# Kernel optimization log

Hardware: AMD Instinct MI355X
Metric: run time of the kernel (lower is better)

## Reference

```python
"""Hybrid diffusion / flow-matching backbone: one inference step.

Two groups of requests share the same DEPTH-layer trunk weights.
 (i)  context pass: x_prompt (BATCH, SEQ, D_MODEL) context tokens, modulated by the
      learned constant c_ctx, read only context tokens (no position, no window).
 (ii) denoising step: x_sample (DEC_BATCH, DEC_SEQ, D_MODEL) latent tokens on a grid
      (row = t // GRID_W, col = t % GRID_W), modulated by c (DEC_BATCH, D_MODEL); they read
      all latent tokens plus the cached context tensors of PAST_LEN context tokens.

Each layer: adaLN (shift, scale, gate from SiLU(cond)) -> RMSNorm -> one combined input
projection feeding three parallel mixers (A: bidirectional RG-LRU with centred width-4
depthwise conv and GeLU gate branch; B: GQA with per-head RMS-normed q/k and 2-D axial
rotary, swept in 128-query blocks; C: windowed GQA (+-128 tokens) with per-head sink logit,
banded blocks) -> per-branch projection to D_MODEL -> per-channel sigmoid branch gates ->
one output projection -> gated residual; then adaLN -> RMSNorm -> ConvFFN (gated MLP with a
centred width-3 depthwise conv on the gate half before GeLU) -> gated residual.
Final RMSNorm on both streams.

Cache / state inputs (leading dim DEC_BATCH):
  cache_kb  (DEC_BATCH, DEPTH, PAST_LEN, KV_HEADS_B, HEAD_DIM)  mixer B context keys (RMS-normed)
  cache_vb  (DEC_BATCH, DEPTH, PAST_LEN, KV_HEADS_B, HEAD_DIM)  mixer B context values
  cache_kc  (DEC_BATCH, DEPTH, PAST_LEN, KV_HEADS_C, HEAD_DIM)  mixer C context keys
  cache_vc  (DEC_BATCH, DEPTH, PAST_LEN, KV_HEADS_C, HEAD_DIM)  mixer C context values
  state_lru (DEC_BATCH, DEPTH, 2, D_LRU)  final context RG-LRU state per direction (0=fwd, 1=bwd)

Returns (y_prompt, y_sample, new_kb, new_vb, new_kc, new_vc, new_lru):
  y_prompt (BATCH, SEQ, D_MODEL), y_sample (DEC_BATCH, DEC_SEQ, D_MODEL),
  new_kb / new_vb (BATCH, DEPTH, SEQ, KV_HEADS_B, HEAD_DIM),
  new_kc / new_vc (BATCH, DEPTH, SEQ, KV_HEADS_C, HEAD_DIM),
  new_lru (BATCH, DEPTH, 2, D_LRU).
"""
import jax
import jax.numpy as jnp
from jax import lax
import numpy as np

D_MODEL = 1024
BATCH = 32
SEQ = 256
DEPTH = 2
DEC_BATCH = 2
DEC_SEQ = 4096
PAST_LEN = 256

GRID_W = 64
D_LRU = 1024
LRU_BLOCKS = 8
LRU_BLOCK = D_LRU // LRU_BLOCKS
LRU_CONV_W = 4
LRU_CONV_PAD_L = 2
LRU_C = 8.0
HEAD_DIM = 64
HEADS_B = 8
KV_HEADS_B = 2
HEADS_C = 8
KV_HEADS_C = 2
D_QB = HEADS_B * HEAD_DIM
D_KVB = KV_HEADS_B * HEAD_DIM
D_QC = HEADS_C * HEAD_DIM
D_KVC = KV_HEADS_C * HEAD_DIM
WINDOW = 128
Q_BLOCK = 128
D_FF = 2816
FFN_CONV_W = 3
FFN_CONV_PAD_L = 1
ROPE_THETA = 10000.0
NORM_EPS = 1e-6
NEG_INF = -1e30
IN_SIZES = (D_LRU, D_LRU, D_QB, D_KVB, D_KVB, D_QC, D_KVC, D_KVC, D_MODEL, D_MODEL, D_MODEL)
D_IN = sum(IN_SIZES)


def rmsnorm(x, g):
    xf = x.astype(jnp.float32)
    y = xf * lax.rsqrt(jnp.mean(xf * xf, axis=-1, keepdims=True) + NORM_EPS)
    return (y * g.astype(jnp.float32)).astype(x.dtype)


def adaln_params(cond, w_mod, b_mod):
    m = jax.nn.silu(cond) @ w_mod + b_mod
    return [t[:, None, :] for t in jnp.split(m, 6, axis=-1)]


def modulate(x, g, shift, scale):
    return rmsnorm(x, g) * (1 + scale) + shift


def split_in(z):
    idx = np.cumsum(np.array(IN_SIZES))[:-1].tolist()
    return jnp.split(z, idx, axis=-1)


def dwconv(x, w, b, pad_left):
    k_w = w.shape[0]
    s = x.shape[1]
    xp = jnp.pad(x, ((0, 0), (pad_left, k_w - 1 - pad_left), (0, 0)))
    y = xp[:, 0:s] * w[0] + b
    for k in range(1, k_w):
        y = y + xp[:, k:k + s] * w[k]
    return y


def _rotate(x, pos):
    nf = x.shape[-1] // 2
    inv = ROPE_THETA ** (-jnp.arange(nf, dtype=jnp.float32) / nf)
    ang = pos.astype(jnp.float32)[:, None] * inv[None, :]
    cos = jnp.cos(ang)[None, :, None, :]
    sin = jnp.sin(ang)[None, :, None, :]
    x1, x2 = x[..., :nf], x[..., nf:]
    return jnp.concatenate([x1 * cos - x2 * sin, x1 * sin + x2 * cos], axis=-1)


def axial_rope(x):
    s = x.shape[1]
    rows = s // GRID_W
    row, col = jnp.meshgrid(jnp.arange(rows), jnp.arange(GRID_W), indexing="ij")
    xf = x.astype(jnp.float32)
    half = x.shape[-1] // 2
    y = jnp.concatenate([_rotate(xf[..., :half], row.reshape(-1)),
                         _rotate(xf[..., half:], col.reshape(-1))], axis=-1)
    return y.astype(x.dtype)


def rglru(x, wa, ba, wx, bx, lam, h0, reverse):
    b, s, c = x.shape
    xb = x.reshape(b, s, LRU_BLOCKS, LRU_BLOCK)
    r = jax.nn.sigmoid(jnp.einsum("bsnc,ncd->bsnd", xb, wa).reshape(b, s, c) + ba)
    i = jax.nn.sigmoid(jnp.einsum("bsnc,ncd->bsnd", xb, wx).reshape(b, s, c) + bx)
    log_a = -LRU_C * r.astype(jnp.float32) * jax.nn.softplus(-lam.astype(jnp.float32))
    a = jnp.exp(log_a)
    u = jnp.sqrt(-jnp.expm1(2.0 * log_a)) * (i * x).astype(jnp.float32)

    def step(h, au):
        a_t, u_t = au
        h = a_t * h + u_t
        return h, h

    h_last, hs = lax.scan(step, h0.astype(jnp.float32),
                          (a.transpose(1, 0, 2), u.transpose(1, 0, 2)), reverse=reverse)
    return hs.transpose(1, 0, 2).astype(x.dtype), h_last


def gqa_blocked(q, k, v, sink=None):
    b, s, hq, hd = q.shape
    hkv = k.shape[2]
    g = hq // hkv
    nb = s // Q_BLOCK
    qb = q.reshape(b, nb, Q_BLOCK, hkv, g, hd).transpose(1, 0, 2, 3, 4, 5)
    scale = hd ** -0.5

    def block(qblk):
        sc = jnp.einsum("bqkgd,blkd->bkgql", qblk, k,
                        preferred_element_type=jnp.float32) * scale
        if sink is None:
            p = jax.nn.softmax(sc, axis=-1)
        else:
            sk = jnp.broadcast_to(sink.astype(jnp.float32).reshape(1, hkv, g, 1, 1),
                                  sc.shape[:-1] + (1,))
            p = jax.nn.softmax(jnp.concatenate([sc, sk], axis=-1), axis=-1)[..., :-1]
        return jnp.einsum("bkgql,blkd->bqkgd", p.astype(v.dtype), v)

    o = lax.map(block, qb)
    return o.transpose(1, 0, 2, 3, 4, 5).reshape(b, s, hq * hd)


def window_attn_latent(q, k, v, k_ctx, v_ctx, sink):
    b, s, hq, hd = q.shape
    hkv = k.shape[2]
    g = hq // hkv
    nb = s // WINDOW
    pad = ((0, 0), (WINDOW, WINDOW), (0, 0), (0, 0))
    kp = jnp.pad(k, pad).reshape(b, nb + 2, WINDOW, hkv, hd)
    vp = jnp.pad(v, pad).reshape(b, nb + 2, WINDOW, hkv, hd)
    k_band = jnp.concatenate([kp[:, :-2], kp[:, 1:-1], kp[:, 2:]], axis=2)
    v_band = jnp.concatenate([vp[:, :-2], vp[:, 1:-1], vp[:, 2:]], axis=2)
    qb = q.reshape(b, nb, WINDOW, hkv, g, hd)
    scale = hd ** -0.5
    s_lat = jnp.einsum("bnqkgd,bnlkd->bnkgql", qb, k_band,
                       preferred_element_type=jnp.float32) * scale
    blk = jnp.arange(nb)[:, None, None] * WINDOW
    q_abs = blk + jnp.arange(WINDOW)[None, :, None]
    k_abs = blk + jnp.arange(3 * WINDOW)[None, None, :] - WINDOW
    valid = (jnp.abs(q_abs - k_abs) <= WINDOW) & (k_abs >= 0) & (k_abs < s)
    s_lat = jnp.where(valid[None, :, None, None], s_lat, NEG_INF)
    s_ctx = jnp.einsum("bnqkgd,blkd->bnkgql", qb, k_ctx,
                       preferred_element_type=jnp.float32) * scale
    sk = jnp.broadcast_to(sink.astype(jnp.float32).reshape(1, 1, hkv, g, 1, 1),
                          s_ctx.shape[:-1] + (1,))
    p = jax.nn.softmax(jnp.concatenate([s_lat, s_ctx, sk], axis=-1), axis=-1)
    p_lat = p[..., :3 * WINDOW].astype(v.dtype)
    p_ctx = p[..., 3 * WINDOW:-1].astype(v.dtype)
    o = (jnp.einsum("bnkgql,bnlkd->bnqkgd", p_lat, v_band)
         + jnp.einsum("bnkgql,blkd->bnqkgd", p_ctx, v_ctx))
    return o.reshape(b, s, hq * hd)


def token_mixers(h, lp, ctx):
    b, s, _ = h.shape
    xa, ya, qb, kb, vb, qc, kc, vc, ga, gb, gc = split_in(h @ lp["w_in"])
    is_ctx = ctx is None
    xconv = dwconv(xa, lp["lru_conv_w"], lp["lru_conv_b"], LRU_CONV_PAD_L)
    h0 = jnp.zeros((b, 2, D_LRU), jnp.float32) if is_ctx else ctx["state"]
    h_f, last_f = rglru(xconv, lp["lru_wa"][0], lp["lru_ba"][0], lp["lru_wx"][0],
                        lp["lru_bx"][0], lp["lru_lam"][0], h0[:, 0], reverse=False)
    h_b, last_b = rglru(xconv, lp["lru_wa"][1], lp["lru_ba"][1], lp["lru_wx"][1],
                        lp["lru_bx"][1], lp["lru_lam"][1], h0[:, 1], reverse=True)
    o_a = (h_f + h_b) * jax.nn.gelu(ya)
    qb = rmsnorm(qb.reshape(b, s, HEADS_B, HEAD_DIM), lp["qnorm_g"])
    kb = rmsnorm(kb.reshape(b, s, KV_HEADS_B, HEAD_DIM), lp["knorm_g"])
    vb = vb.reshape(b, s, KV_HEADS_B, HEAD_DIM)
    qc = qc.reshape(b, s, HEADS_C, HEAD_DIM)
    kc = kc.reshape(b, s, KV_HEADS_C, HEAD_DIM)
    vc = vc.reshape(b, s, KV_HEADS_C, HEAD_DIM)
    if is_ctx:
        o_b = gqa_blocked(qb, kb, vb)
        o_c = gqa_blocked(qc, kc, vc, lp["sink_c"])
    else:
        o_b = gqa_blocked(axial_rope(qb),
                          jnp.concatenate([ctx["kb"], axial_rope(kb)], axis=1),
                          jnp.concatenate([ctx["vb"], vb], axis=1))
        o_c = window_attn_latent(axial_rope(qc), axial_rope(kc), vc,
                                 ctx["kc"], ctx["vc"], lp["sink_c"])
    merged = (jax.nn.sigmoid(ga) * (o_a @ lp["w_oa"])
              + jax.nn.sigmoid(gb) * (o_b @ lp["w_ob"])
              + jax.nn.sigmoid(gc) * (o_c @ lp["w_oc"]))
    out = merged @ lp["w_out"]
    if is_ctx:
        return out, (kb, vb, kc, vc, jnp.stack([last_f, last_b], axis=1))
    return out, None


def conv_ffn(h, lp):
    gate, val = jnp.split(h @ lp["w_up"], 2, axis=-1)
    gate = dwconv(gate, lp["ffn_conv_w"], lp["ffn_conv_b"], FFN_CONV_PAD_L)
    return (jax.nn.gelu(gate) * val) @ lp["w_down"]


def layer(x, cond, lp, ctx):
    sh1, sc1, g1, sh2, sc2, g2 = adaln_params(cond, lp["w_mod"], lp["b_mod"])
    mix, ctx_out = token_mixers(modulate(x, lp["norm1_g"], sh1, sc1), lp, ctx)
    x = x + g1 * mix
    x = x + g2 * conv_ffn(modulate(x, lp["norm2_g"], sh2, sc2), lp)
    return x, ctx_out


def setup_inputs(seed: int = 0) -> dict:
    key = jax.random.key(seed)
    ks = jax.random.split(key, 40)

    def nrm(k, shape, scale):
        return jax.random.normal(k, shape, jnp.float32) * scale

    a0 = jax.random.uniform(ks[20], (DEPTH, 2, D_LRU), jnp.float32, 0.9, 0.999)
    return {
        "x_prompt": nrm(ks[0], (BATCH, SEQ, D_MODEL), 1.0),
        "x_sample": nrm(ks[1], (DEC_BATCH, DEC_SEQ, D_MODEL), 1.0),
        "c": nrm(ks[2], (DEC_BATCH, D_MODEL), 1.0),
        "cache_kb": nrm(ks[3], (DEC_BATCH, DEPTH, PAST_LEN, KV_HEADS_B, HEAD_DIM), 1.0),
        "cache_vb": nrm(ks[4], (DEC_BATCH, DEPTH, PAST_LEN, KV_HEADS_B, HEAD_DIM), 1.0),
        "cache_kc": nrm(ks[5], (DEC_BATCH, DEPTH, PAST_LEN, KV_HEADS_C, HEAD_DIM), 1.0),
        "cache_vc": nrm(ks[6], (DEC_BATCH, DEPTH, PAST_LEN, KV_HEADS_C, HEAD_DIM), 1.0),
        "state_lru": nrm(ks[7], (DEC_BATCH, DEPTH, 2, D_LRU), 0.5),
        "c_ctx": nrm(ks[8], (D_MODEL,), 1.0),
        "norm1_g": 1.0 + nrm(ks[9], (DEPTH, D_MODEL), 0.02),
        "norm2_g": 1.0 + nrm(ks[10], (DEPTH, D_MODEL), 0.02),
        "w_mod": nrm(ks[11], (DEPTH, D_MODEL, 6 * D_MODEL), 0.5 * D_MODEL ** -0.5),
        "b_mod": nrm(ks[12], (DEPTH, 6 * D_MODEL), 0.02),
        "w_in": nrm(ks[13], (DEPTH, D_MODEL, D_IN), D_MODEL ** -0.5),
        "lru_conv_w": nrm(ks[14], (DEPTH, LRU_CONV_W, D_LRU), LRU_CONV_W ** -0.5),
        "lru_conv_b": nrm(ks[15], (DEPTH, D_LRU), 0.02),
        "lru_wa": nrm(ks[16], (DEPTH, 2, LRU_BLOCKS, LRU_BLOCK, LRU_BLOCK), LRU_BLOCK ** -0.5),
        "lru_ba": nrm(ks[17], (DEPTH, 2, D_LRU), 0.02),
        "lru_wx": nrm(ks[18], (DEPTH, 2, LRU_BLOCKS, LRU_BLOCK, LRU_BLOCK), LRU_BLOCK ** -0.5),
        "lru_bx": nrm(ks[19], (DEPTH, 2, D_LRU), 0.02),
        "lru_lam": jnp.log(a0) - jnp.log1p(-a0),
        "qnorm_g": 1.0 + nrm(ks[21], (DEPTH, HEAD_DIM), 0.02),
        "knorm_g": 1.0 + nrm(ks[22], (DEPTH, HEAD_DIM), 0.02),
        "sink_c": nrm(ks[23], (DEPTH, HEADS_C), 0.5),
        "w_oa": nrm(ks[24], (DEPTH, D_LRU, D_MODEL), D_LRU ** -0.5),
        "w_ob": nrm(ks[25], (DEPTH, D_QB, D_MODEL), D_QB ** -0.5),
        "w_oc": nrm(ks[26], (DEPTH, D_QC, D_MODEL), D_QC ** -0.5),
        "w_out": nrm(ks[27], (DEPTH, D_MODEL, D_MODEL), D_MODEL ** -0.5),
        "w_up": nrm(ks[28], (DEPTH, D_MODEL, 2 * D_FF), D_MODEL ** -0.5),
        "ffn_conv_w": nrm(ks[29], (DEPTH, FFN_CONV_W, D_FF), FFN_CONV_W ** -0.5),
        "ffn_conv_b": nrm(ks[30], (DEPTH, D_FF), 0.02),
        "w_down": nrm(ks[31], (DEPTH, D_FF, D_MODEL), D_FF ** -0.5),
        "final_g": 1.0 + nrm(ks[32], (D_MODEL,), 0.02),
    }


def reference(x_prompt, x_sample, c, cache_kb, cache_vb, cache_kc, cache_vc, state_lru,
              c_ctx, norm1_g, norm2_g, w_mod, b_mod, w_in, lru_conv_w, lru_conv_b,
              lru_wa, lru_ba, lru_wx, lru_bx, lru_lam, qnorm_g, knorm_g, sink_c,
              w_oa, w_ob, w_oc, w_out, w_up, ffn_conv_w, ffn_conv_b, w_down, final_g):
    stacked = {
        "norm1_g": norm1_g, "norm2_g": norm2_g, "w_mod": w_mod, "b_mod": b_mod,
        "w_in": w_in, "lru_conv_w": lru_conv_w, "lru_conv_b": lru_conv_b,
        "lru_wa": lru_wa, "lru_ba": lru_ba, "lru_wx": lru_wx, "lru_bx": lru_bx,
        "lru_lam": lru_lam, "qnorm_g": qnorm_g, "knorm_g": knorm_g, "sink_c": sink_c,
        "w_oa": w_oa, "w_ob": w_ob, "w_oc": w_oc, "w_out": w_out, "w_up": w_up,
        "ffn_conv_w": ffn_conv_w, "ffn_conv_b": ffn_conv_b, "w_down": w_down,
    }
    cond_ctx = c_ctx[None, :]
    xp, xs = x_prompt, x_sample
    kbs, vbs, kcs, vcs, lrus = [], [], [], [], []
    for l in range(DEPTH):
        lp = {name: arr[l] for name, arr in stacked.items()}
        xp, (kb_l, vb_l, kc_l, vc_l, lru_l) = layer(xp, cond_ctx, lp, None)
        kbs.append(kb_l)
        vbs.append(vb_l)
        kcs.append(kc_l)
        vcs.append(vc_l)
        lrus.append(lru_l)
        cached = {"kb": cache_kb[:, l], "vb": cache_vb[:, l], "kc": cache_kc[:, l],
                  "vc": cache_vc[:, l], "state": state_lru[:, l]}
        xs, _ = layer(xs, c, lp, cached)
    y_prompt = rmsnorm(xp, final_g)
    y_sample = rmsnorm(xs, final_g)
    new_kb = jnp.stack(kbs, axis=1)
    new_vb = jnp.stack(vbs, axis=1)
    new_kc = jnp.stack(kcs, axis=1)
    new_vc = jnp.stack(vcs, axis=1)
    new_lru = jnp.stack(lrus, axis=1)
    return (y_prompt, y_sample, new_kb, new_vb, new_kc, new_vc, new_lru)
```

## Files before the change

kernel.hip:

```cpp
#include <hip/hip_runtime.h>
#include <cstdio>
#include <cstdint>
#include <cmath>

#ifndef MK_PER_PHASE
#define MK_PER_PHASE 0
#endif

#define LAS __attribute__((address_space(3)))
#define GAS __attribute__((address_space(1)))
typedef _Float16 h16;
typedef _Float16 h16x8 __attribute__((ext_vector_type(8)));
typedef _Float16 h16x4 __attribute__((ext_vector_type(4)));
typedef _Float16 h16x2 __attribute__((ext_vector_type(2)));
typedef short s16x4 __attribute__((ext_vector_type(4)));
typedef float f32x2 __attribute__((ext_vector_type(2)));
typedef float f32x4 __attribute__((ext_vector_type(4)));
typedef float f32x16 __attribute__((ext_vector_type(16)));
typedef unsigned u32x2 __attribute__((ext_vector_type(2)));
typedef unsigned u32x4 __attribute__((ext_vector_type(4)));

constexpr int DM = 1024, NTOK = 16384, NCTX = 8192, SEQ = 256, LSEQ = 4096, NB_CTX = 32, NB_LAT = 2, DEPTH = 2;
constexpr int DIN = 6656, NMAIN = 3584, NGATE = 3072, DFF = 2816, DUP = 5632, DLRU = 1024;
constexpr int C_XA = 0, C_YA = 1024, C_QB = 2048, C_KB = 2560, C_VB = 2688, C_QC = 2816, C_KC = 3328, C_VC = 3456;
constexpr float NORM_EPS = 1e-6f;
constexpr float LOG2E = 1.4426950408889634f;
constexpr float QSCALE = 0.125f * LOG2E;
constexpr size_t O_Y = 0, O_KB = 16777216, O_VB = 18874368, O_KC = 20971520, O_VC = 23068672, O_LRU = 25165824, O_END = 25296896;
constexpr size_t MiB = 1u << 20;
constexpr size_t WS_CTL = 0, CTL_ZERO_BYTES = 64 * 1024;
constexpr size_t WS_MOD = 1 * MiB;
constexpr size_t WS_ROPE = 1 * MiB + 256 * 1024;
constexpr size_t WS_AGG = 1 * MiB + 320 * 1024;
constexpr size_t WS_CACHE = 2 * MiB;
constexpr size_t WS_W = 3 * MiB;
constexpr size_t W_IN = 0, W_OA = W_IN + (size_t)DIN * DM * 2, W_OB = W_OA + (size_t)DM * 1024 * 2, W_OC = W_OB + (size_t)DM * 512 * 2,
                 W_OUT = W_OC + (size_t)DM * 512 * 2, W_UP = W_OUT + (size_t)DM * DM * 2, W_DOWN = W_UP + (size_t)DUP * DM * 2,
                 W_LRU = W_DOWN + (size_t)DM * DFF * 2, W_END = W_LRU + (size_t)2 * 2 * 8 * 128 * 128 * 2;
static_assert(W_END <= 37 * MiB, "weights region");
constexpr size_t WS_H = 40 * MiB;
constexpr size_t WS_ZU = 72 * MiB;
constexpr size_t ZU_OA = (size_t)NTOK * NMAIN * 2, ZU_OB = ZU_OA + (size_t)NTOK * 1024 * 2, ZU_OC = ZU_OB + (size_t)NTOK * 512 * 2;
constexpr size_t WS_END = WS_ZU + (size_t)NTOK * DUP * 2;
static_assert(WS_END == 248 * MiB, "ws map");

__device__ __forceinline__ unsigned pk_h2(float lo, float hi) { f32x2 v = {lo, hi}; h16x2 h = __builtin_convertvector(v, h16x2); return __builtin_bit_cast(unsigned, h); }
__device__ __forceinline__ void unpack8(u32x4 w, float* x) { h16x8 h = __builtin_bit_cast(h16x8, w);
#pragma unroll
    for (int j = 0; j < 8; ++j) x[j] = (float)h[j]; }
__device__ __forceinline__ u32x4 pack8(const float* x) { u32x4 w; w.x = pk_h2(x[0], x[1]); w.y = pk_h2(x[2], x[3]); w.z = pk_h2(x[4], x[5]); w.w = pk_h2(x[6], x[7]); return w; }
__device__ __forceinline__ float fast_exp2(float x) { return __builtin_amdgcn_exp2f(x); }
__device__ __forceinline__ float fast_rcp(float x) { return __builtin_amdgcn_rcpf(x); }
__device__ __forceinline__ float sigmoidf_(float x) { return fast_rcp(1.0f + fast_exp2(-LOG2E * x)); }
__device__ __forceinline__ float gelu_tanh(float x) { const float t = x + 0.044715f * x * x * x; return x * fast_rcp(1.0f + fast_exp2(-2.0f * 0.7978845608028654f * LOG2E * t)); }
__device__ __forceinline__ float wave_sum(float v) {
#pragma unroll
    for (int o = 1; o < 64; o <<= 1) v += __shfl_xor(v, o);
    return v;
}

namespace pg8 {
constexpr int BM = 256, BK = 64, HALF = 128, HTB = HALF * BK * 2, STAGE_BYTES = 8 * HTB, NXCD = 8, WGM = 8;
__host__ __device__ __forceinline__ int lds_byte(int r, int c) { const int st = (r >> 4) * 2 + (c >> 5), rr = r & 15, cc = c & 31, ob = rr * 64 + cc * 2; return st * 1024 + (ob ^ (((ob >> 9) & 1) << 5)); }
__host__ __device__ __forceinline__ void stage_rc(int b, int& R, int& C) { const int st = b / 1024, sb = b % 1024, swz = sb ^ (((sb >> 9) & 1) << 5); R = (st >> 1) * 16 + swz / 64; C = (st & 1) * 32 + (swz % 64) / 2; }
__host__ __device__ __forceinline__ int perm32(int rho) { const int n = rho >> 4, i = rho & 15; return 8 * (i >> 2) + 4 * n + (i & 3); }
struct Unit { int pm, pn; };
struct Gemm { const h16* A; const h16* Bt; int M, N, K, lda; };
struct StaticOrder {
    int nM, nN, nwg, G, c;
    __host__ __device__ void init(int M, int N, int G_, int c_) { nM = M / BM; nN = N / BM; nwg = nM * nN; G = G_; c = c_; }
    __host__ __device__ bool next(int i, Unit& u) const {
        const long L = (long)i * G + c; if (L >= nwg) return false;
        int wgid = (int)L; { const int q = nwg / NXCD, r = nwg % NXCD, xcd = wgid % NXCD, off = wgid / NXCD; wgid = (xcd < r ? xcd * (q + 1) : r * (q + 1) + (xcd - r) * q) + off; }
        const int nig = WGM * nN, gid = wgid / nig, fm = gid * WGM, gsz = (nM - fm) < WGM ? (nM - fm) : WGM;
        u.pm = fm + ((wgid % nig) % gsz); u.pn = (wgid % nig) / gsz; return true;
    }
    __device__ __forceinline__ void a_ready(const Unit&) const {}
    __device__ __forceinline__ void done(const Unit&) const {}
};

template <int ACT> struct EpiF16 {
    static constexpr bool PERM = true, AFTER_DRAIN = false;
    h16* O; int ldc;
    __device__ __forceinline__ void operator()(const f32x4 (&acc)[2][2][4][2], const Unit& u, int wr, int wc, int fr, int fq) const {
        const int row0 = u.pm * BM + wr * 64 + fr, col0 = u.pn * BM + wc * 32 + 8 * fq;
#pragma unroll
        for (int ai = 0; ai < 2; ++ai)
#pragma unroll
            for (int m = 0; m < 4; ++m) { h16* rowp = O + (size_t)(row0 + ai * HALF + m * 16) * ldc + col0;
#pragma unroll
                for (int bj = 0; bj < 2; ++bj) { f32x4 v0 = acc[ai][bj][m][0], v1 = acc[ai][bj][m][1];
                    if (ACT == 1) {
#pragma unroll
                        for (int j = 0; j < 4; ++j) { v0[j] = sigmoidf_(v0[j]); v1[j] = sigmoidf_(v1[j]); } }
                    u32x4 w; w.x = pk_h2(v0[0], v0[1]); w.y = pk_h2(v0[2], v0[3]); w.z = pk_h2(v1[0], v1[1]); w.w = pk_h2(v1[2], v1[3]);
                    *(u32x4*)(rowp + bj * HALF) = w; } }
    }
};
template <int ACCUM> struct EpiGateMul {
    static constexpr bool PERM = true, AFTER_DRAIN = false;
    h16* Mg; const h16* G; int gcol0;
    __device__ __forceinline__ void operator()(const f32x4 (&acc)[2][2][4][2], const Unit& u, int wr, int wc, int fr, int fq) const {
        const int row0 = u.pm * BM + wr * 64 + fr, col0 = u.pn * BM + wc * 32 + 8 * fq;
#pragma unroll
        for (int ai = 0; ai < 2; ++ai)
#pragma unroll
            for (int m = 0; m < 4; ++m) { const size_t row = (size_t)(row0 + ai * HALF + m * 16);
#pragma unroll
                for (int bj = 0; bj < 2; ++bj) {
                    const u32x4 gw = *(const u32x4*)(G + row * NGATE + gcol0 + col0 + bj * HALF);
                    float g[8]; unpack8(gw, g);
                    float o[8];
                    if (ACCUM) { const u32x4 mw = *(const u32x4*)(Mg + row * DM + col0 + bj * HALF); unpack8(mw, o); }
                    else {
#pragma unroll
                        for (int j = 0; j < 8; ++j) o[j] = 0.f; }
                    const f32x4 v0 = acc[ai][bj][m][0], v1 = acc[ai][bj][m][1];
#pragma unroll
                    for (int j = 0; j < 4; ++j) { o[j] += g[j] * v0[j]; o[4 + j] += g[4 + j] * v1[j]; }
                    *(u32x4*)(Mg + row * DM + col0 + bj * HALF) = pack8(o); }
                asm volatile("" ::: "memory"); }
    }
};
struct EpiRes {
    static constexpr bool PERM = false, AFTER_DRAIN = false;
    const float* base_ctx; const float* base_lat; float* X; const float* gate;
    __device__ __forceinline__ void operator()(const f32x4 (&acc)[2][2][4][2], const Unit& u, int wr, int wc, int fr, int fq) const {
        const int cond = u.pm < 32 ? 0 : (u.pm < 48 ? 1 : 2);
        const float* gp = gate + (size_t)cond * 6144;
        const float* bp = u.pm < 32 ? base_ctx + (size_t)u.pm * BM * DM : base_lat + (size_t)(u.pm - 32) * BM * DM;
        float* xp = X + (size_t)u.pm * BM * DM;
        const int r0 = wr * 64 + fr, col0 = u.pn * BM + wc * 32 + 4 * fq;
#pragma unroll
        for (int ai = 0; ai < 2; ++ai)
#pragma unroll
            for (int m = 0; m < 4; ++m) { const size_t off = (size_t)(r0 + ai * HALF + m * 16) * DM + col0;
#pragma unroll
                for (int bj = 0; bj < 2; ++bj)
#pragma unroll
                    for (int n = 0; n < 2; ++n) { const f32x4 b = *(const f32x4*)(bp + off + bj * HALF + n * 16); const f32x4 gvv = *(const f32x4*)(gp + col0 + bj * HALF + n * 16);
                        *(f32x4*)(xp + off + bj * HALF + n * 16) = b + gvv * acc[ai][bj][m][n]; }
                asm volatile("" ::: "memory"); }
    }
};

template <class Epi, class Sched, bool ALIGN_EPI = false, bool SP2 = false>
__device__ __forceinline__ void gemm_phase(LAS unsigned char* lds, const Gemm g, const Sched& S, const Epi& E) {
    int tid_ = threadIdx.x; asm volatile("" : "+v"(tid_));
    const int tid = tid_, wid = __builtin_amdgcn_readfirstlane(tid >> 6), lane = tid & 63, wr = wid >> 2, wc = wid & 3, fr = lane & 15, fq = lane >> 4;
    const int K = g.K, nt = K / BK, lda = g.lda;
    unsigned voffA[2], voffB[2];
#pragma unroll
    for (int i = 0; i < 2; ++i) { int R, C; stage_rc(tid * 16 + i * 8192, R, C); const int Rb = Epi::PERM ? ((R & ~31) + perm32(R & 31)) : R;
        voffA[i] = (unsigned)(R * lda + C) * 2u; voffB[i] = (unsigned)(Rb * K + C) * 2u; }
    const size_t kstep = (size_t)(BK * 2);
    const size_t hstepA = (size_t)HALF * lda * 2, hstepB = (size_t)HALF * K * 2;
    const size_t tstepA = 2 * hstepA, tstepB = 2 * hstepB;
    const unsigned ldsw = (unsigned)wid * 1024u;
    const int aoff = lds_byte(wr * 64 + fr, fq * 8), boff = lds_byte(wc * 32 + fr, fq * 8);
#define PG8_SA(b, h) (((b) * 2 + (h)) * HTB)
#define PG8_SB(b, h) ((4 + (b) * 2 + (h)) * HTB)
#define PG8_STAGE(bufoff, gbase, voff) do { _Pragma("unroll") for (int _i = 0; _i < 2; ++_i) \
        __builtin_amdgcn_global_load_lds((const unsigned*)((const char*)(gbase) + (voff)[_i]), (LAS unsigned*)(lds + (bufoff) + ldsw + _i * 8192), 16, 0, 0); } while (0)
#define PG8_LDA(dst, b, h) do { _Pragma("unroll") for (int m = 0; m < 4; ++m) _Pragma("unroll") for (int k = 0; k < 2; ++k) dst[m][k] = *(const LAS h16x8*)(lds + PG8_SA(b, h) + aoff + m * 2048 + k * 1024); } while (0)
#define PG8_LDB(dst, b, h) do { _Pragma("unroll") for (int n = 0; n < 2; ++n) _Pragma("unroll") for (int k = 0; k < 2; ++k) dst[n][k] = *(const LAS h16x8*)(lds + PG8_SB(b, h) + boff + n * 2048 + k * 1024); } while (0)
#define PG8_MMA(ai, bj, At, Bt) do { __builtin_amdgcn_s_setprio(1); _Pragma("unroll") for (int m = 0; m < 4; ++m) _Pragma("unroll") for (int n = 0; n < 2; ++n) _Pragma("unroll") for (int k = 0; k < 2; ++k) \
        acc[ai][bj][m][n] = __builtin_amdgcn_mfma_f32_16x16x32_f16(Bt[n][k], At[m][k], acc[ai][bj][m][n], 0, 0, 0); __builtin_amdgcn_s_setprio(0); } while (0)
#define PG8_WAIT_V(n) asm volatile("s_waitcnt vmcnt(" #n ")" ::: "memory")
#define PG8_WAIT_L(n) asm volatile("s_waitcnt lgkmcnt(" #n ")" ::: "memory")
#define PG8_BAR __builtin_amdgcn_s_barrier()
#define PG8_SCHED __builtin_amdgcn_sched_barrier(0)
    Unit cur, nxt; int ui = 0;
    if (!S.next(0, cur)) return;
    f32x4 acc[2][2][4][2];
#pragma unroll
    for (int a = 0; a < 2; ++a)
#pragma unroll
        for (int b = 0; b < 2; ++b)
#pragma unroll
            for (int m = 0; m < 4; ++m)
#pragma unroll
                for (int n = 0; n < 2; ++n) acc[a][b][m][n] = (f32x4){0.f, 0.f, 0.f, 0.f};
    h16x8 At[4][2], B0[2][2], B1[2][2];
    const char* cA = (const char*)g.A + (size_t)cur.pm * tstepA; const char* cB = (const char*)g.Bt + (size_t)cur.pn * tstepB;
    S.a_ready(cur);
    if constexpr (SP2) {
        PG8_STAGE(PG8_SB(0, 0), cB, voffB); PG8_STAGE(PG8_SB(0, 1), cB + hstepB, voffB); PG8_STAGE(PG8_SA(0, 0), cA, voffA); PG8_STAGE(PG8_SA(0, 1), cA + hstepA, voffA);
        if (wr == 1) PG8_BAR;
        PG8_WAIT_V(2); PG8_BAR;
        PG8_STAGE(PG8_SB(1, 0), cB + kstep, voffB); PG8_STAGE(PG8_SA(1, 0), cA + kstep, voffA); PG8_STAGE(PG8_SB(1, 1), cB + hstepB + kstep, voffB);
        PG8_WAIT_V(6); PG8_BAR;
    } else {
        PG8_STAGE(PG8_SB(0, 0), cB, voffB); PG8_STAGE(PG8_SA(0, 0), cA, voffA); PG8_STAGE(PG8_SB(0, 1), cB + hstepB, voffB); PG8_STAGE(PG8_SA(0, 1), cA + hstepA, voffA);
        if (wr == 1) PG8_BAR;
        PG8_WAIT_V(4); PG8_BAR;
        PG8_STAGE(PG8_SB(1, 0), cB + kstep, voffB); PG8_STAGE(PG8_SA(1, 0), cA + kstep, voffA); PG8_STAGE(PG8_SB(1, 1), cB + hstepB + kstep, voffB);
        PG8_WAIT_V(6); PG8_BAR;
    }
    for (;;) {
        const bool has_next = S.next(ui + 1, nxt);
        const char* nA = has_next ? (const char*)g.A + (size_t)nxt.pm * tstepA : cA; const char* nB = has_next ? (const char*)g.Bt + (size_t)nxt.pn * tstepB : cB;
        for (int t = 0; t < nt; t += 2) {
            const bool last = (t == nt - 2);
            const char* a1 = cA + (size_t)(t + 1) * kstep;
            const char* a2 = last ? nA : cA + (size_t)(t + 2) * kstep; const char* b2 = last ? nB : cB + (size_t)(t + 2) * kstep;
            const char* a3 = a2 + kstep; const char* b3 = b2 + kstep;
            if (last && has_next) S.a_ready(nxt);
            if constexpr (SP2) {
            PG8_LDB(B0, 0, 0); PG8_LDB(B1, 0, 1); PG8_SCHED; PG8_LDA(At, 0, 0); PG8_STAGE(PG8_SA(1, 1), a1 + hstepA, voffA);
            PG8_WAIT_V(8); PG8_WAIT_L(0); PG8_BAR; PG8_MMA(0, 0, At, B0); PG8_MMA(0, 1, At, B1); PG8_BAR; PG8_SCHED;
            PG8_LDA(At, 0, 1); PG8_STAGE(PG8_SB(0, 0), b2, voffB); PG8_STAGE(PG8_SB(0, 1), b2 + hstepB, voffB); PG8_STAGE(PG8_SA(0, 0), a2, voffA);
            PG8_WAIT_V(8); PG8_WAIT_L(0); PG8_BAR; PG8_MMA(1, 0, At, B0); PG8_MMA(1, 1, At, B1); PG8_BAR; PG8_SCHED;
            PG8_LDB(B0, 1, 0); PG8_LDB(B1, 1, 1); PG8_SCHED; PG8_LDA(At, 1, 0); PG8_STAGE(PG8_SA(0, 1), a2 + hstepA, voffA);
            PG8_WAIT_V(8); PG8_WAIT_L(0); PG8_BAR; PG8_MMA(0, 0, At, B0); PG8_MMA(0, 1, At, B1); PG8_BAR; PG8_SCHED;
            PG8_LDA(At, 1, 1); PG8_STAGE(PG8_SB(1, 0), b3, voffB); PG8_STAGE(PG8_SB(1, 1), b3 + hstepB, voffB); PG8_STAGE(PG8_SA(1, 0), a3, voffA);
            PG8_WAIT_V(8); PG8_WAIT_L(0); PG8_BAR; PG8_MMA(1, 0, At, B0); PG8_MMA(1, 1, At, B1); PG8_BAR; PG8_SCHED;
            } else {
            PG8_LDB(B0, 0, 0); PG8_SCHED; PG8_LDA(At, 0, 0); PG8_STAGE(PG8_SA(1, 1), a1 + hstepA, voffA);
            PG8_WAIT_L(8); PG8_BAR; PG8_WAIT_L(0); PG8_MMA(0, 0, At, B0); PG8_BAR; PG8_SCHED;
            PG8_LDB(B1, 0, 1); PG8_STAGE(PG8_SB(0, 0), b2, voffB);
            PG8_BAR; PG8_WAIT_L(0); PG8_MMA(0, 1, At, B1); PG8_BAR;
            PG8_LDA(At, 0, 1); PG8_STAGE(PG8_SA(0, 0), a2, voffA);
            PG8_BAR; PG8_WAIT_L(0); PG8_MMA(1, 0, At, B0); PG8_BAR; PG8_SCHED;
            PG8_STAGE(PG8_SB(0, 1), b2 + hstepB, voffB);
            PG8_WAIT_V(6); PG8_BAR; PG8_MMA(1, 1, At, B1); PG8_BAR;
            PG8_LDB(B0, 1, 0); PG8_SCHED; PG8_LDA(At, 1, 0); PG8_STAGE(PG8_SA(0, 1), a2 + hstepA, voffA);
            PG8_WAIT_L(8); PG8_BAR; PG8_WAIT_L(0); PG8_MMA(0, 0, At, B0); PG8_BAR; PG8_SCHED;
            PG8_LDB(B1, 1, 1); PG8_STAGE(PG8_SB(1, 0), b3, voffB);
            PG8_BAR; PG8_WAIT_L(0); PG8_MMA(0, 1, At, B1); PG8_BAR;
            PG8_LDA(At, 1, 1); PG8_STAGE(PG8_SA(1, 0), a3, voffA);
            PG8_BAR; PG8_WAIT_L(0); PG8_MMA(1, 0, At, B0); PG8_BAR; PG8_SCHED;
            PG8_STAGE(PG8_SB(1, 1), b3 + hstepB, voffB);
            PG8_WAIT_V(6); PG8_BAR; PG8_MMA(1, 1, At, B1); PG8_BAR;
            }
        }
        if constexpr (ALIGN_EPI) { if (wr == 0) PG8_BAR; }
        if constexpr (!Epi::AFTER_DRAIN) { E(acc, cur, wr, wc, fr, fq); S.done(cur); }
        if (!has_next) break;
#pragma unroll
        for (int a = 0; a < 2; ++a)
#pragma unroll
            for (int b = 0; b < 2; ++b)
#pragma unroll
                for (int m = 0; m < 4; ++m)
#pragma unroll
                    for (int n = 0; n < 2; ++n) acc[a][b][m][n] = (f32x4){0.f, 0.f, 0.f, 0.f};
        cur = nxt; cA = nA; cB = nB; ++ui;
        if constexpr (ALIGN_EPI) { if (wr == 1) PG8_BAR; }
    }
    PG8_WAIT_V(0);
    if constexpr (!ALIGN_EPI) { if (wr == 0) PG8_BAR; }
    PG8_BAR;
#undef PG8_SA
#undef PG8_SB
#undef PG8_STAGE
#undef PG8_LDA
#undef PG8_LDB
#undef PG8_MMA
#undef PG8_WAIT_V
#undef PG8_WAIT_L
#undef PG8_BAR
#undef PG8_SCHED
}
}

constexpr int NWAVES = 8, NTHREADS = 512;
constexpr int RING_BYTES = 131072;
constexpr int LDSCTL_OFF = RING_BYTES, MISC_OFF = LDSCTL_OFF + 320;
constexpr int LDS_BYTES = 147456;

typedef GAS unsigned gu32;
#define RLX_AGENT __ATOMIC_RELAXED, __HIP_MEMORY_SCOPE_AGENT
#define LDS_WAIT() asm volatile("s_waitcnt lgkmcnt(0)" ::: "memory")
#define VM_WAIT() asm volatile("s_waitcnt vmcnt(0)" ::: "memory")

#define XB_TMO      128
#define XB_XCNT(j)  (256  + 64 * (j))
#define XB_XSUB(j)  (1280 + 64 * (j))
#define XB_XGEN(j)  (2304 + 64 * (j))
#define XB_TOP      3328
#define XB_TOPGEN   3392
#define XCD_BAR_WORDS 3456
#define XB_SPIN_CAP (1u << 18)
__device__ __forceinline__ unsigned xb_ld(unsigned* p)              { return __hip_atomic_load(p, __ATOMIC_RELAXED, __HIP_MEMORY_SCOPE_AGENT); }
__device__ __forceinline__ unsigned xb_add(unsigned* p, unsigned v) { return __hip_atomic_fetch_add(p, v, __ATOMIC_RELAXED, __HIP_MEMORY_SCOPE_AGENT); }
__device__ __forceinline__ unsigned xb_xcc_id() { return (unsigned)__builtin_amdgcn_s_getreg((3 << 11) | 20) & 0xFu; }
#define XB_SPIN(cond, bar) do { unsigned _sp = 0; while (cond) { __builtin_amdgcn_s_sleep(1); \
    if ((++_sp & 255u) == 0u) { if (xb_ld(&(bar)[XB_TMO])) break; if (_sp > XB_SPIN_CAP) { atomicAdd(&(bar)[XB_TMO], 1u); break; } } } } while (0)
struct XcdBarrier { unsigned* bar; unsigned x; volatile LAS unsigned* st; };
__device__ __forceinline__ XcdBarrier xcd_barrier_post(unsigned* bar, volatile LAS unsigned* st) {
    XcdBarrier b; b.bar = bar; b.x = xb_xcc_id(); b.st = st;
    if (threadIdx.x == 0) (void)xb_add(&bar[XB_XCNT(b.x)], 1u);
    return b;
}
__device__ __forceinline__ void xcd_barrier_complete(unsigned* bar, unsigned x, unsigned& nloc, unsigned& nx) {
    const unsigned G = gridDim.x * gridDim.y * gridDim.z;
    unsigned sum, cnt, mine, sp = 0u;
    for (;;) {
        sum = 0u; cnt = 0u; mine = 0u;
#pragma unroll
        for (unsigned j = 0; j < 16; ++j) { const unsigned c = xb_ld(&bar[XB_XCNT(j)]); sum += c; cnt += (c > 0u) ? 1u : 0u; mine = (j == x) ? c : mine; }
        if (sum == G) break;
        __builtin_amdgcn_s_sleep(1);
        if ((++sp & 255u) == 0u) { if (xb_ld(&bar[XB_TMO])) break; if (sp > XB_SPIN_CAP) { atomicAdd(&bar[XB_TMO], 1u); break; } }
    }
    nloc = mine > 0u ? mine : 1u; nx = cnt > 0u ? cnt : 1u;
}
__device__ __forceinline__ void xcd_barrier(const XcdBarrier& b) {
    asm volatile("s_waitcnt vmcnt(0)" ::: "memory");
    __syncthreads();
    if (threadIdx.x == 0) {
        unsigned* bar = b.bar;
        __builtin_amdgcn_s_waitcnt(0);
        unsigned nloc = b.st[0], nx = b.st[1];
        if (nloc == 0u) { xcd_barrier_complete(bar, b.x, nloc, nx); b.st[0] = nloc; b.st[1] = nx; }
        const unsigned old = xb_add(&bar[XB_XSUB(b.x)], 1u);
        const unsigned gen = old / nloc;
        if (old + 1u == (gen + 1u) * nloc) {
            __builtin_amdgcn_fence(__ATOMIC_RELEASE, "agent");
            asm volatile("s_waitcnt vmcnt(0)" ::: "memory");
            const unsigned og = xb_add(&bar[XB_TOP], 1u);
            const unsigned tg = og / nx;
            if (og + 1u == (tg + 1u) * nx) xb_add(&bar[XB_TOPGEN], 1u);
            else XB_SPIN(xb_ld(&bar[XB_TOPGEN]) == tg, bar);
            __builtin_amdgcn_fence(__ATOMIC_ACQUIRE, "agent");
            xb_add(&bar[XB_XGEN(b.x)], 1u);
            asm volatile("s_waitcnt vmcnt(0)" ::: "memory");
        } else {
            XB_SPIN(xb_ld(&bar[XB_XGEN(b.x)]) == gen, bar);
            __builtin_amdgcn_fence(__ATOMIC_ACQUIRE, "agent");
            asm volatile("s_waitcnt vmcnt(0)" ::: "memory");
        }
    }
    __syncthreads();
}
constexpr int CW_BAR = 4096;
static_assert((CW_BAR + XCD_BAR_WORDS) * 4 <= (int)CTL_ZERO_BYTES, "ctl");

struct Args {
    const float* in[33]; float* out; unsigned char* ws; int ph_lo, ph_hi;
};
typedef const float* cfp_t;
struct Frame {
    LAS unsigned char* lds;
    int tid, lane, wave, vcu, G;
    const __attribute__((address_space(4))) cfp_t* in; float* out; unsigned char* ws; float* out0; unsigned char* ws0;
    __device__ __forceinline__ void refresh() { int t = threadIdx.x; asm volatile("" : "+v"(t)); tid = t; lane = t & 63; wave = __builtin_amdgcn_readfirstlane(t >> 6);
        const __attribute__((address_space(4))) cfp_t* p = (const __attribute__((address_space(4))) cfp_t*)__builtin_amdgcn_kernarg_segment_ptr(); asm volatile("" : "+s"(p)); in = p;
        float* o_ = out0; unsigned char* w_ = ws0; asm volatile("" : "+s"(o_), "+s"(w_)); out = o_; ws = w_; }
};
enum { I_XP = 0, I_XS, I_C, I_CKB, I_CVB, I_CKC, I_CVC, I_STATE, I_CCTX, I_N1G, I_N2G, I_WMOD, I_BMOD, I_WIN, I_LCW, I_LCB, I_LWA, I_LBA, I_LWX, I_LBX, I_LAM,
       I_QNG, I_KNG, I_SINK, I_WOA, I_WOB, I_WOC, I_WOUT, I_WUP, I_FCW, I_FCB, I_WDOWN, I_FING };

__device__ __forceinline__ void transpose_item(const float* W, int K, int N, h16* WT, LAS float* scr, int item, int lane) {
    const int nblk = N / 32, kb = item / nblk, nb = item % nblk, k0 = 64 * kb, n0 = 32 * nb;
#pragma unroll 8
    for (int i = 0; i < 32; ++i) { const int kk = 2 * i + (lane >> 5); scr[kk * 33 + (lane & 31)] = W[(size_t)(k0 + kk) * N + n0 + (lane & 31)]; }
    LDS_WAIT(); asm volatile("" ::: "memory");
    const int c = lane & 7;
#pragma unroll
    for (int j = 0; j < 4; ++j) { const int n = (lane >> 3) + 8 * j; const LAS float* s = scr + (8 * c) * 33 + n;
        u32x4 o; o.x = pk_h2(s[0 * 33], s[1 * 33]); o.y = pk_h2(s[2 * 33], s[3 * 33]); o.z = pk_h2(s[4 * 33], s[5 * 33]); o.w = pk_h2(s[6 * 33], s[7 * 33]);
        *(u32x4*)(WT + (size_t)(n0 + n) * K + k0 + 8 * c) = o; }
    LDS_WAIT(); asm volatile("" ::: "memory");
}
__device__ __forceinline__ void phase_convert_weights(Frame& F, int l) {
    LAS float* scr = (LAS float*)(F.lds + F.wave * 16384);
    const int gw = F.vcu * NWAVES + F.wave, NGW = F.G * NWAVES;
    unsigned char* wb = F.ws + WS_W;
    constexpr int IT_IN = (DM / 64) * (DIN / 32), IT_OA = (1024 / 64) * (DM / 32), IT_OB = (512 / 64) * (DM / 32), IT_OUT = (DM / 64) * (DM / 32),
                  IT_UP = (DM / 64) * (DUP / 32), IT_DOWN = (DFF / 64) * (DM / 32), IT_LRU1 = (128 / 64) * (128 / 32), IT_LRU = 32 * IT_LRU1;
    constexpr int NITEMS = IT_IN + IT_OA + 2 * IT_OB + IT_OUT + IT_UP + IT_DOWN + IT_LRU;
    for (int it = gw; it < NITEMS; it += NGW) {
        int r = it;
        if (r < IT_IN) { transpose_item(F.in[I_WIN] + (size_t)l * DM * DIN, DM, DIN, (h16*)(wb + W_IN), scr, r, F.lane); continue; } r -= IT_IN;
        if (r < IT_OA) { transpose_item(F.in[I_WOA] + (size_t)l * 1024 * DM, 1024, DM, (h16*)(wb + W_OA), scr, r, F.lane); continue; } r -= IT_OA;
        if (r < IT_OB) { transpose_item(F.in[I_WOB] + (size_t)l * 512 * DM, 512, DM, (h16*)(wb + W_OB), scr, r, F.lane); continue; } r -= IT_OB;
        if (r < IT_OB) { transpose_item(F.in[I_WOC] + (size_t)l * 512 * DM, 512, DM, (h16*)(wb + W_OC), scr, r, F.lane); continue; } r -= IT_OB;
        if (r < IT_OUT) { transpose_item(F.in[I_WOUT] + (size_t)l * DM * DM, DM, DM, (h16*)(wb + W_OUT), scr, r, F.lane); continue; } r -= IT_OUT;
        if (r < IT_UP) { transpose_item(F.in[I_WUP] + (size_t)l * DM * DUP, DM, DUP, (h16*)(wb + W_UP), scr, r, F.lane); continue; } r -= IT_UP;
        if (r < IT_DOWN) { transpose_item(F.in[I_WDOWN] + (size_t)l * DFF * DM, DFF, DM, (h16*)(wb + W_DOWN), scr, r, F.lane); continue; } r -= IT_DOWN;
        {
            const int mi = r / IT_LRU1, sub = r % IT_LRU1, dir = mi >> 4, gate = (mi >> 3) & 1, n = mi & 7;
            const float* src = (gate ? F.in[I_LWX] : F.in[I_LWA]) + ((size_t)((l * 2 + dir) * 8 + n)) * 128 * 128;
            transpose_item(src, 128, 128, (h16*)(wb + W_LRU) + (size_t)mi * 128 * 128, scr, sub, F.lane);
        }
    }
}
__device__ __forceinline__ void phase_prep_misc(Frame& F) {
    LAS float* sil = (LAS float*)F.lds;
    LAS float* part = (LAS float*)(F.lds + 16384);
    float* mod = (float*)(F.ws + WS_MOD);
    for (int item = F.vcu; item < 192; item += F.G) {
        const int l = item / 96, n0 = (item % 96) * 64;
        __syncthreads();
        for (int i = F.tid; i < 3 * 1024; i += NTHREADS) { const int j = i >> 10, k = i & 1023;
            const float v = j == 0 ? F.in[I_CCTX][k] : F.in[I_C][(j - 1) * 1024 + k]; sil[i] = v * sigmoidf_(v); }
        __syncthreads();
        const float* wp = F.in[I_WMOD] + (size_t)l * DM * 6144 + n0 + F.lane;
        float a0 = 0.f, a1 = 0.f, a2 = 0.f;
        const int kb = F.wave * 128;
#pragma unroll 8
        for (int k = 0; k < 128; ++k) { const float w = wp[(size_t)(kb + k) * 6144]; a0 += w * sil[kb + k]; a1 += w * sil[1024 + kb + k]; a2 += w * sil[2048 + kb + k]; }
        part[(F.wave * 3 + 0) * 64 + F.lane] = a0; part[(F.wave * 3 + 1) * 64 + F.lane] = a1; part[(F.wave * 3 + 2) * 64 + F.lane] = a2;
        __syncthreads();
        if (F.tid < 192) { const int j = F.tid >> 6, c = F.tid & 63; float s = F.in[I_BMOD][l * 6144 + n0 + c];
#pragma unroll
            for (int w = 0; w < 8; ++w) s += part[(w * 3 + j) * 64 + c];
            mod[((size_t)l * 3 + j) * 6144 + n0 + c] = s; }
    }
    __syncthreads();
    const int gt = F.vcu * NTHREADS + F.tid, NGT = F.G * NTHREADS;
    float* rope = (float*)(F.ws + WS_ROPE);
    for (int i = gt; i < 64 * 16; i += NGT) { const int pos = i >> 4, fi = i & 15; const float inv = expf(-(float)fi * (1.0f / 16.0f) * 9.210340371976184f);
        const float ang = (float)pos * inv; rope[2 * i] = cosf(ang); rope[2 * i + 1] = sinf(ang); }
    h16* cache = (h16*)(F.ws + WS_CACHE);
    for (int i = gt; i < 4 * 131072 / 4; i += NGT) { const int kind = i / 32768, e = (i % 32768) * 4;
        const float* src = kind == 0 ? F.in[I_CKB] : kind == 1 ? F.in[I_CVB] : kind == 2 ? F.in[I_CKC] : F.in[I_CVC];
        const f32x4 v = *(const f32x4*)(src + e); u32x2 w; w.x = pk_h2(v[0], v[1]); w.y = pk_h2(v[2], v[3]); *(u32x2*)(cache + (size_t)kind * 131072 + e) = w; }
}

__device__ __forceinline__ const float* xrow_ptr(const Frame& F, int layer_src_is_input, int row) {
    if (layer_src_is_input) return row < NCTX ? F.in[I_XP] + (size_t)row * DM : F.in[I_XS] + (size_t)(row - NCTX) * DM;
    return F.out + O_Y + (size_t)row * DM;
}
__device__ __forceinline__ void phase_norm_mod(Frame& F, int from_input, const float* g, const float* mod_l, int shift_chunk) {
    const int gw = F.vcu * NWAVES + F.wave, NGW = F.G * NWAVES;
    h16* H = (h16*)(F.ws + WS_H);
    int cur_cond = -1; f32x4 gs[4], sh[4];
    for (int row = gw; row < NTOK; row += NGW) {
        const int cond = row < NCTX ? 0 : (row < NCTX + LSEQ ? 1 : 2);
        if (cond != cur_cond) { cur_cond = cond; const float* mp = mod_l + (size_t)cond * 6144;
#pragma unroll
            for (int j = 0; j < 4; ++j) { const int c = F.lane * 4 + 256 * j; const f32x4 gg = *(const f32x4*)(g + c); const f32x4 sc = *(const f32x4*)(mp + (shift_chunk + 1) * 1024 + c);
                gs[j] = gg * (sc + 1.0f); sh[j] = *(const f32x4*)(mp + shift_chunk * 1024 + c); } }
        const f32x4* xr = (const f32x4*)xrow_ptr(F, from_input, row) + F.lane;
        f32x4 v[4]; float s = 0.f;
#pragma unroll
        for (int j = 0; j < 4; ++j) { v[j] = xr[64 * j]; s += (v[j].x * v[j].x + v[j].y * v[j].y) + (v[j].z * v[j].z + v[j].w * v[j].w); }
        const float rstd = 1.0f / sqrtf(wave_sum(s) * (1.0f / DM) + NORM_EPS);
        u32x2* o8 = (u32x2*)(H + (size_t)row * DM) + F.lane;
#pragma unroll
        for (int j = 0; j < 4; ++j) { const f32x4 y = v[j] * rstd * gs[j] + sh[j]; u32x2 w; w.x = pk_h2(y.x, y.y); w.y = pk_h2(y.z, y.w); o8[64 * j] = w; }
    }
}
__device__ __forceinline__ void phase_final_norm(Frame& F) {
    const int gw = F.vcu * NWAVES + F.wave, NGW = F.G * NWAVES;
    f32x4 gg[4];
#pragma unroll
    for (int j = 0; j < 4; ++j) gg[j] = *(const f32x4*)(F.in[I_FING] + F.lane * 4 + 256 * j);
    for (int row = gw; row < NTOK; row += NGW) {
        f32x4* xr = (f32x4*)(F.out + O_Y + (size_t)row * DM) + F.lane;
        f32x4 v[4]; float s = 0.f;
#pragma unroll
        for (int j = 0; j < 4; ++j) { v[j] = xr[64 * j]; s += (v[j].x * v[j].x + v[j].y * v[j].y) + (v[j].z * v[j].z + v[j].w * v[j].w); }
        const float rstd = 1.0f / sqrtf(wave_sum(s) * (1.0f / DM) + NORM_EPS);
#pragma unroll
        for (int j = 0; j < 4; ++j) xr[64 * j] = v[j] * rstd * gg[j];
    }
}

__device__ __forceinline__ void phase_qk(Frame& F, int l, bool write_out = true) {
    const int gw = F.vcu * NWAVES + F.wave, NGW = F.G * NWAVES, lane = F.lane;
    h16* Z = (h16*)(F.ws + WS_ZU);
    const float* rope = (const float*)(F.ws + WS_ROPE);
    const float* qg = F.in[I_QNG] + l * 64; const float* kg = F.in[I_KNG] + l * 64;
    const int hl = lane & 7, hc0 = hl * 8;
    float qgv[8], kgv[8];
#pragma unroll
    for (int j = 0; j < 8; ++j) { qgv[j] = qg[hc0 + j]; kgv[j] = kg[hc0 + j]; }
    for (int row = gw; row < NTOK; row += NGW) {
        const bool is_ctx = row < NCTX;
        int rpos = 0, cpos = 0, b = 0, t = 0;
        if (is_ctx) { b = row >> 8; t = row & 255; } else { const int tt = (row - NCTX) & (LSEQ - 1); rpos = tt >> 6; cpos = tt & 63; }
        h16* zr = Z + (size_t)row * NMAIN;
#pragma unroll
        for (int pass = 0; pass < 3; ++pass) {
            const int col = C_QB + pass * 512 + lane * 8;
            int kind;
            if (pass == 0) kind = 0; else if (pass == 1) kind = lane < 8 * 2 ? 1 : (lane < 8 * 4 ? 2 : 3); else kind = lane < 32 ? 3 : (lane < 48 ? 4 : 5);
            const u32x4 w = *(const u32x4*)(zr + col);
            float x[8]; unpack8(w, x);
            if (kind <= 1) {
                float s = 0.f;
#pragma unroll
                for (int j = 0; j < 8; ++j) s += x[j] * x[j];
                s += __shfl_xor(s, 1); s += __shfl_xor(s, 2); s += __shfl_xor(s, 4);
                const float rstd = 1.0f / sqrtf(s * (1.0f / 64.0f) + NORM_EPS);
#pragma unroll
                for (int j = 0; j < 8; ++j) x[j] = x[j] * rstd * (kind == 0 ? qgv[j] : kgv[j]);
            }
            if (!is_ctx) {
                float p[8];
#pragma unroll
                for (int j = 0; j < 8; ++j) p[j] = __shfl_xor(x[j], 2);
                if (kind == 0 || kind == 1 || kind == 3 || kind == 4) {
                    const int half = hl >> 2, second = (hl >> 1) & 1, f0 = (hl & 1) * 8, pos = half ? cpos : rpos;
                    const float* tp = rope + ((size_t)pos * 16 + f0) * 2;
#pragma unroll
                    for (int j = 0; j < 8; ++j) { const float cs = tp[2 * j], sn = tp[2 * j + 1]; x[j] = second ? (p[j] * sn + x[j] * cs) : (x[j] * cs - p[j] * sn); }
                }
            }
            if (kind == 0 || kind == 3) {
#pragma unroll
                for (int j = 0; j < 8; ++j) x[j] *= QSCALE;
            }
            if (kind != 2 && kind != 5) *(u32x4*)(zr + col) = pack8(x);
            if (write_out && is_ctx && (kind == 1 || kind == 2 || kind == 4 || kind == 5)) {
                const size_t ob = kind == 1 ? O_KB : kind == 2 ? O_VB : kind == 4 ? O_KC : O_VC;
                const int c128 = (kind == 1 || kind == 2) ? (col - (kind == 1 ? C_KB : C_VB)) : (col - (kind == 4 ? C_KC : C_VC));
                float* op = F.out + ob + ((size_t)((b * 2 + l) * 256 + t)) * 128 + c128;
                *(f32x4*)op = (f32x4){x[0], x[1], x[2], x[3]}; *(f32x4*)(op + 4) = (f32x4){x[4], x[5], x[6], x[7]};
            }
        }
    }
}

__device__ __forceinline__ int img_off(int row, int ch) { return row * 256 + ((((ch >> 3) ^ (row & 15)) << 4) | ((ch & 7) << 1)); }
template <int MODE, int DIR>
__device__ __forceinline__ void lru_scan(Frame& F, int l, int row0, int n, int lat_b, int lat_chunk, int ctx_b, bool write_out, int cb) {
    LAS unsigned char* img = F.lds; LAS unsigned char* hx = F.lds + 65536;
    const int lane = F.lane, r32 = lane & 31, hi = lane >> 5, hm = hi ^ DIR;
    const int C = n * 128 + cb * 32 + r32;
    h16x8 Br[8], Bi[8];
    {
        const h16* wr_ = (const h16*)(F.ws + WS_W + W_LRU) + ((size_t)((DIR * 2 + 0) * 8 + n) * 128 + cb * 32 + r32) * 128 + 8 * hi;
        const h16* wi_ = (const h16*)(F.ws + WS_W + W_LRU) + ((size_t)((DIR * 2 + 1) * 8 + n) * 128 + cb * 32 + r32) * 128 + 8 * hi;
#pragma unroll
        for (int ks = 0; ks < 8; ++ks) { Br[ks] = *(const h16x8*)(wr_ + 16 * ks); Bi[ks] = *(const h16x8*)(wi_ + 16 * ks); }
    }
    const float ba = F.in[I_LBA][(size_t)(l * 2 + DIR) * DLRU + C], bx = F.in[I_LBX][(size_t)(l * 2 + DIR) * DLRU + C];
    const float lam = F.in[I_LAM][(size_t)(l * 2 + DIR) * DLRU + C];
    const float sp = (-lam > 20.f) ? -lam : log1pf(expf(-lam));
    const float k8 = -8.0f * sp * LOG2E;
    const float nba = -LOG2E * ba, nbx = -LOG2E * bx;
    float H = 0.f, aggP = 1.f;
    if (MODE == 2) {
        const float* agg = (const float*)(F.ws + WS_AGG);
        H = F.in[I_STATE][(size_t)((lat_b * 2 + l) * 2 + DIR) * DLRU + C];
        float ap[15], au[15];
#pragma unroll
        for (int k = 0; k < 15; ++k) { const int ch = DIR == 0 ? k : 15 - k; const bool use = DIR == 0 ? (ch < lat_chunk) : (ch > lat_chunk);
            const float* p = agg + ((size_t)((lat_b * 16 + (use ? ch : 0)) * 2 + DIR) * DLRU + C) * 2; ap[k] = use ? p[0] : 1.f; au[k] = use ? p[1] : 0.f; }
#pragma unroll
        for (int k = 0; k < 15; ++k) H = ap[k] * H + au[k];
    }
    const int xoff = (cb * 32 + r32) * 2;
    const int xch = cb * 4 + (r32 >> 3), xel = (r32 & 7) * 2; (void)xoff;
#pragma unroll 1
    for (int step = 0; step < 8; ++step) {
        if (step == 4) __syncthreads();
        const int rb = DIR == 0 ? step : 7 - step;
        f32x16 ar = {}, ai = {};
#pragma unroll
        for (int ks = 0; ks < 8; ++ks) {
            const h16x8 af = *(const LAS h16x8*)(img + (rb * 32 + r32) * 256 + (((2 * ks + hi) ^ (r32 & 15)) << 4));
            ar = __builtin_amdgcn_mfma_f32_32x32x16_f16(af, Br[ks], ar, 0, 0, 0);
            ai = __builtin_amdgcn_mfma_f32_32x32x16_f16(af, Bi[ks], ai, 0, 0, 0);
        }
        float an[16], un[16];
#pragma unroll
        for (int r = 0; r < 16; ++r) {
            const int tk = rb * 32 + 8 * (r >> 2) + 4 * hi + (r & 3);
            const float xv = (float)*(const LAS h16*)(img + tk * 256 + ((xch ^ (tk & 15)) << 4) + xel);
            const float rr = fast_rcp(1.0f + fast_exp2(__builtin_fmaf(ar[r], -LOG2E, nba)));
            const float ii = fast_rcp(1.0f + fast_exp2(__builtin_fmaf(ai[r], -LOG2E, nbx)));
            const float av = fast_exp2(k8 * rr);
            an[r] = av;
            un[r] = __builtin_amdgcn_sqrtf(__builtin_fmaf(-av, av, 1.0f)) * (ii * xv);
        }
#define SA(r) (DIR ? an[15 - (r)] : an[(r)])
#define SU(r) (DIR ? un[15 - (r)] : un[(r)])
        float P[4], U[4];
#pragma unroll
        for (int g = 0; g < 4; ++g) {
            float p = 1.f, uu = 0.f;
#pragma unroll
            for (int i = 0; i < 4; ++i) { uu = SA(4 * g + i) * uu + SU(4 * g + i); p *= SA(4 * g + i); }
            P[g] = p; U[g] = uu;
        }
        float PP[4], UP[4];
#pragma unroll
        for (int g = 0; g < 4; ++g) { PP[g] = __shfl_xor(P[g], 32); UP[g] = __shfl_xor(U[g], 32); }
        float Hs[4];
        {
            float h = H;
#pragma unroll
            for (int s2 = 0; s2 < 8; ++s2) {
                const int g = s2 >> 1; const int sh = s2 & 1;
                const float p = (sh == hm) ? P[g] : PP[g], uu = (sh == hm) ? U[g] : UP[g];
                if (sh == hm) Hs[g] = h;
                h = p * h + uu;
            }
            H = h;
        }
        if (MODE == 1) { float p = 1.f;
#pragma unroll
            for (int g = 0; g < 4; ++g) p *= P[g] * PP[g];
            aggP *= p; }
        if (MODE != 1) {
#pragma unroll
            for (int g = 0; g < 4; ++g) { float h = Hs[g];
#pragma unroll
                for (int i = 0; i < 4; ++i) { const int r = 4 * g + i; h = SA(r) * h + SU(r);
                    const int rn = DIR ? 15 - r : r;
                    const int tk = rb * 32 + 8 * (rn >> 2) + 4 * hi + (rn & 3);
                    LAS h16* hp = (LAS h16*)(hx + tk * 256 + ((xch ^ (tk & 15)) << 4) + xel);
                    if (step < 4) *hp = (h16)h; else *hp = (h16)(h + (float)*hp); } }
        }
#undef SA
#undef SU
    }
    if (MODE == 0 && hi == 0 && write_out) F.out[O_LRU + (size_t)((ctx_b * 2 + l) * 2 + DIR) * DLRU + C] = H;
    if (MODE == 1 && hi == 0) { float* agg = (float*)(F.ws + WS_AGG) + ((size_t)((lat_b * 16 + lat_chunk) * 2 + DIR) * DLRU + C) * 2; agg[0] = aggP; agg[1] = H; }
}
template <int MODE>
__device__ __forceinline__ void lru_unit(Frame& F, int l, int row0, int n, int seq_first, int seq_last, int lat_b, int lat_chunk, int ctx_b, bool write_out = true) {
    LAS unsigned char* img = F.lds; LAS unsigned char* hx = F.lds + 65536;
    const h16* Z = (const h16*)(F.ws + WS_ZU);
    const int tid = F.tid;
    __syncthreads();
    {
        const int cc = tid & 15, tg = tid >> 4; const int ch0 = n * 128 + cc * 8;
        float w0[8], w1[8], w2[8], w3[8], bb[8];
        const float* cw = F.in[I_LCW] + (size_t)l * 4 * DLRU + ch0; const float* cb = F.in[I_LCB] + (size_t)l * DLRU + ch0;
#pragma unroll
        for (int j = 0; j < 8; ++j) { w0[j] = cw[j]; w1[j] = cw[DLRU + j]; w2[j] = cw[2 * DLRU + j]; w3[j] = cw[3 * DLRU + j]; bb[j] = cb[j]; }
        const int t0 = tg * 8;
        u32x4 raw[11];
#pragma unroll
        for (int i = 0; i < 11; ++i) { const int t = t0 - 2 + i; const bool ok = (t >= 0 || !seq_first) && (t < 256 || !seq_last);
            raw[i] = ok ? *(const u32x4*)(Z + (size_t)(row0 + t) * NMAIN + C_XA + ch0) : (u32x4){0u, 0u, 0u, 0u}; }
        float xm2[8], xm1[8], x0[8], xp1[8];
        unpack8(raw[0], xm2); unpack8(raw[1], xm1); unpack8(raw[2], x0);
#pragma unroll
        for (int i = 0; i < 8; ++i) {
            unpack8(raw[3 + i], xp1);
            float y[8];
#pragma unroll
            for (int j = 0; j < 8; ++j) y[j] = bb[j] + w0[j] * xm2[j] + w1[j] * xm1[j] + w2[j] * x0[j] + w3[j] * xp1[j];
            *(LAS u32x4*)(img + img_off(t0 + i, cc * 8)) = pack8(y);
#pragma unroll
            for (int j = 0; j < 8; ++j) { xm2[j] = xm1[j]; xm1[j] = x0[j]; x0[j] = xp1[j]; }
        }
    }
    __syncthreads();
    const int dir = F.wave >> 2, cb = F.wave & 3;
    if (dir == 0) lru_scan<MODE, 0>(F, l, row0, n, lat_b, lat_chunk, ctx_b, write_out, cb);
    else          lru_scan<MODE, 1>(F, l, row0, n, lat_b, lat_chunk, ctx_b, write_out, cb);
    if (MODE != 1) {
        __syncthreads();
        h16* OA = (h16*)(F.ws + WS_ZU + ZU_OA);
#pragma unroll
        for (int k = 0; k < 8; ++k) { const int i = tid + NTHREADS * k, tk = i >> 4, cc = i & 15;
            float hs[8], ya[8], o[8];
            unpack8(*(const LAS u32x4*)(hx + img_off(tk, cc * 8)), hs);
            unpack8(*(const u32x4*)(Z + (size_t)(row0 + tk) * NMAIN + C_YA + n * 128 + cc * 8), ya);
#pragma unroll
            for (int j = 0; j < 8; ++j) o[j] = hs[j] * gelu_tanh(ya[j]);
            *(u32x4*)(OA + (size_t)(row0 + tk) * 1024 + n * 128 + cc * 8) = pack8(o); }
    }
}

struct AttnDesc {
    const h16* Qz; h16* O;
    const h16* Kc; const h16* Vc;
    const h16* Kz; const h16* Vz;
    int nc, zt0, nz;
    int windowed;
    const float* sink;
    int kvh, q0;
};
__device__ __forceinline__ void attn_unit(Frame& F, const AttnDesc& D, const h16* Qrow0  , h16* Orow0  ) {
    LAS unsigned char* lds = F.lds;
    const int tid = F.tid, lane = F.lane, wave = F.wave, r32 = lane & 31, hi = lane >> 5;
    const int head = D.kvh * 4 + (wave >> 1);
    const int qpos = D.q0 + (wave & 1) * 32 + r32;
    const int NT = D.nc + D.nz;
    h16x8 qr[4];
    { const h16* qp = Qrow0 + (size_t)qpos * NMAIN + head * 64 + 8 * hi;
#pragma unroll
      for (int d0 = 0; d0 < 4; ++d0) qr[d0] = *(const h16x8*)(qp + 16 * d0); }
    const int krow = tid >> 3, kch = tid & 7; const int kdst = krow * 128 + ((kch ^ ((krow >> 1) & 7)) << 4);
    const int vrow = 16 * (wave & 3) + (lane >> 2), vcol = (wave >> 2) * 32 + (lane & 3) * 8; const int vdst = wave * 1024 + lane * 16;
    auto ktile_ptr = [&](int j, int row, int col, bool isV) -> const h16* {
        if (j < D.nc) return (isV ? D.Vc : D.Kc) + (size_t)(64 * j + row) * 128 + col;
        return (isV ? D.Vz : D.Kz) + (size_t)((D.zt0 + (j - D.nc)) * 64 + row) * NMAIN + col;
    };
    u32x4 kreg, vreg;
    kreg = *(const u32x4*)ktile_ptr(0, krow, kch * 8, false); vreg = *(const u32x4*)ktile_ptr(0, vrow, vcol, true);
    __syncthreads();
    *(LAS u32x4*)(lds + kdst) = kreg; *(LAS u32x4*)(lds + 16384 + vdst) = vreg;
    __syncthreads();
    float m_run, l_run;
    if (D.sink) { m_run = D.sink[head] * LOG2E; l_run = hi == 0 ? 1.f : 0.f; } else { m_run = -1e30f; l_run = 0.f; }
    f32x16 o0 = {}, o1 = {};
    LAS float* wsf = (LAS float*)(lds + 32768) + wave * 64;
    const int kfoff = r32 * 128;
    const int ksw = (r32 >> 1) & 7;
    const int vp0 = ((lane >> 4) & 1) * 32 + (lane & 3) * 8 + (4 * hi + ((lane & 15) >> 2)) * 64;
#pragma unroll 1
    for (int j = 0; j < NT; ++j) {
        const int buf = j & 1;
        if (j + 1 < NT) { kreg = *(const u32x4*)ktile_ptr(j + 1, krow, kch * 8, false); vreg = *(const u32x4*)ktile_ptr(j + 1, vrow, vcol, true); }
        LAS unsigned char* Kb = lds + buf * 8192; LAS unsigned char* Vb = lds + 16384 + buf * 8192;
        f32x16 p0 = {}, p1 = {};
#pragma unroll
        for (int d0 = 0; d0 < 4; ++d0) {
            const int co = ((2 * d0 + hi) ^ ksw) << 4;
            const h16x8 k0 = *(const LAS h16x8*)(Kb + kfoff + co);
            const h16x8 k1 = *(const LAS h16x8*)(Kb + 4096 + kfoff + co);
            p0 = __builtin_amdgcn_mfma_f32_32x32x16_f16(k0, qr[d0], p0, 0, 0, 0);
            p1 = __builtin_amdgcn_mfma_f32_32x32x16_f16(k1, qr[d0], p1, 0, 0, 0);
        }
        if (D.windowed && j >= D.nc) {
            const int kb0 = (D.zt0 + (j - D.nc)) * 64 + 4 * hi;
#pragma unroll
            for (int r = 0; r < 16; ++r) { const int kp = kb0 + (r & 3) + 8 * (r >> 2);
                const int d0_ = qpos - kp, d1_ = qpos - (kp + 32);
                if (d0_ > 128 || d0_ < -128) p0[r] = -1e30f;
                if (d1_ > 128 || d1_ < -128) p1[r] = -1e30f; }
        }
        float mx = fmaxf(p0[0], p1[0]);
#pragma unroll
        for (int r = 1; r < 16; ++r) mx = fmaxf(mx, fmaxf(p0[r], p1[r]));
        mx = fmaxf(mx, __shfl_xor(mx, 32));
        const float m_new = fmaxf(m_run, mx);
        const float alpha = fast_exp2(m_run - m_new);
        m_run = m_new;
        float rs = 0.f;
#pragma unroll
        for (int r = 0; r < 16; ++r) { p0[r] = fast_exp2(p0[r] - m_new); p1[r] = fast_exp2(p1[r] - m_new); rs += p0[r] + p1[r]; }
        l_run = l_run * alpha + rs;
        if (hi == 0) wsf[r32] = alpha;
        LDS_WAIT();
#pragma unroll
        for (int r = 0; r < 16; ++r) { const float f = wsf[(r & 3) + 8 * (r >> 2) + 4 * hi]; o0[r] *= f; o1[r] *= f; }
        u32x4 pw[4];
        pw[0] = (u32x4){pk_h2(p0[0], p0[1]), pk_h2(p0[2], p0[3]), pk_h2(p0[4], p0[5]), pk_h2(p0[6], p0[7])};
        pw[1] = (u32x4){pk_h2(p0[8], p0[9]), pk_h2(p0[10], p0[11]), pk_h2(p0[12], p0[13]), pk_h2(p0[14], p0[15])};
        pw[2] = (u32x4){pk_h2(p1[0], p1[1]), pk_h2(p1[2], p1[3]), pk_h2(p1[4], p1[5]), pk_h2(p1[6], p1[7])};
        pw[3] = (u32x4){pk_h2(p1[8], p1[9]), pk_h2(p1[10], p1[11]), pk_h2(p1[12], p1[13]), pk_h2(p1[14], p1[15])};
#pragma unroll
        for (int ks = 0; ks < 4; ++ks) {
            const h16x8 pa = __builtin_bit_cast(h16x8, pw[ks]);
#pragma unroll
            for (int d0 = 0; d0 < 2; ++d0) {
                const s16x4 lo = __builtin_amdgcn_ds_read_tr16_b64_v4i16((LAS s16x4*)(Vb + vp0 + d0 * 4096 + ks * 1024));
                const s16x4 hh = __builtin_amdgcn_ds_read_tr16_b64_v4i16((LAS s16x4*)(Vb + vp0 + d0 * 4096 + ks * 1024 + 512));
                typedef short s16x8 __attribute__((ext_vector_type(8)));
                const s16x8 vv = {lo[0], lo[1], lo[2], lo[3], hh[0], hh[1], hh[2], hh[3]};
                const h16x8 vf = __builtin_bit_cast(h16x8, vv);
                if (d0 == 0) o0 = __builtin_amdgcn_mfma_f32_32x32x16_f16(pa, vf, o0, 0, 0, 0);
                else         o1 = __builtin_amdgcn_mfma_f32_32x32x16_f16(pa, vf, o1, 0, 0, 0);
            }
        }
        if (j + 1 < NT) { *(LAS u32x4*)(lds + (buf ^ 1) * 8192 + kdst) = kreg; *(LAS u32x4*)(lds + 16384 + (buf ^ 1) * 8192 + vdst) = vreg; }
        __syncthreads();
    }
    l_run += __shfl_xor(l_run, 32);
    if (hi == 0) wsf[32 + r32] = l_run;
    LDS_WAIT();
    h16* op = Orow0 + (size_t)(D.q0 + (wave & 1) * 32) * 512 + head * 64 + r32;
#pragma unroll
    for (int r = 0; r < 16; ++r) { const int q = (r & 3) + 8 * (r >> 2) + 4 * hi; const float rl = fast_rcp(wsf[32 + q]);
        op[(size_t)q * 512] = (h16)(o0[r] * rl); op[(size_t)q * 512 + 32] = (h16)(o1[r] * rl); }
}
__device__ __forceinline__ void attn_dispatch(Frame& F, int l, int type, int u) {
    const h16* Z = (const h16*)(F.ws + WS_ZU);
    const h16* cache = (const h16*)(F.ws + WS_CACHE);
    AttnDesc D; D.sink = nullptr; D.windowed = 0; D.Kc = nullptr; D.Vc = nullptr; D.nc = 0;
    const bool isC = type & 1;
    const int qcol = isC ? C_QC : C_QB, kcol = isC ? C_KC : C_KB, vcol = isC ? C_VC : C_VB;
    h16* Obase = (h16*)(F.ws + WS_ZU + (isC ? ZU_OC : ZU_OB));
    size_t row_seq0;
    if (type < 2) {
        const int b = u >> 7, kvh = (u >> 6) & 1, qb = u & 63;
        row_seq0 = (size_t)NCTX + (size_t)b * LSEQ; D.kvh = kvh; D.q0 = qb * 64;
        D.Kc = cache + ((size_t)(isC ? 2 : 0) * 131072) + (size_t)((b * 2 + l) * 256) * 128 + kvh * 64;
        D.Vc = cache + ((size_t)(isC ? 3 : 1) * 131072) + (size_t)((b * 2 + l) * 256) * 128 + kvh * 64;
        D.nc = 4;
        if (!isC) { D.zt0 = 0; D.nz = 64; }
        else { int lo = qb - 2; if (lo < 0) lo = 0; int hi_ = qb + 2; if (hi_ > 63) hi_ = 63; D.zt0 = lo; D.nz = hi_ - lo + 1; D.windowed = 1; }
    } else {
        const int b = u >> 3, kvh = (u >> 2) & 1, qb = u & 3;
        row_seq0 = (size_t)b * SEQ; D.kvh = kvh; D.q0 = qb * 64; D.zt0 = 0; D.nz = 4;
    }
    if (isC) D.sink = F.in[I_SINK] + l * 8;
    D.Kz = Z + row_seq0 * NMAIN + kcol + D.kvh * 64; D.Vz = Z + row_seq0 * NMAIN + vcol + D.kvh * 64;
    attn_unit(F, D, Z + row_seq0 * NMAIN + qcol, Obase + row_seq0 * 512);
}

__device__ __forceinline__ void phase_ffn_act(Frame& F, int l) {
    h16* U = (h16*)(F.ws + WS_ZU);
    const int gt = F.vcu * NTHREADS + F.tid, NGT = F.G * NTHREADS;
    constexpr int NCC = DFF / 8, NRUN = NTOK / 64;
    for (int it = gt; it < NCC * NRUN; it += NGT) {
        const int cc = it % NCC, run = it / NCC; const int c0 = cc * 8, r0 = run * 64;
        const bool first = (r0 < NCTX) ? ((r0 & 255) == 0) : (((r0 - NCTX) & (LSEQ - 1)) == 0);
        const bool last = (r0 < NCTX) ? (((r0 + 64) & 255) == 0) : ((((r0 + 64) - NCTX) & (LSEQ - 1)) == 0);
        float w0[8], w1[8], w2[8], bb[8];
        const float* cw = F.in[I_FCW] + (size_t)l * 3 * DFF + c0; const float* cb = F.in[I_FCB] + (size_t)l * DFF + c0;
#pragma unroll
        for (int j = 0; j < 8; ++j) { w0[j] = cw[j]; w1[j] = cw[DFF + j]; w2[j] = cw[2 * DFF + j]; bb[j] = cb[j]; }
        float gp[8], gc[8], gn[8];
        if (first) {
#pragma unroll
            for (int j = 0; j < 8; ++j) gp[j] = 0.f; } else unpack8(*(const u32x4*)(U + (size_t)(r0 - 1) * DUP + c0), gp);
        unpack8(*(const u32x4*)(U + (size_t)r0 * DUP + c0), gc);
#pragma unroll 4
        for (int i = 0; i < 64; ++i) {
            const int r = r0 + i;
            if (i == 63 && last) {
#pragma unroll
                for (int j = 0; j < 8; ++j) gn[j] = 0.f; } else unpack8(*(const u32x4*)(U + (size_t)(r + 1) * DUP + c0), gn);
            float v[8]; unpack8(*(const u32x4*)(U + (size_t)r * DUP + DFF + c0), v);
            float o[8];
#pragma unroll
            for (int j = 0; j < 8; ++j) { const float g = bb[j] + w0[j] * gp[j] + w1[j] * gc[j] + w2[j] * gn[j]; o[j] = gelu_tanh(g) * v[j]; gp[j] = gc[j]; gc[j] = gn[j]; }
            *(u32x4*)(U + (size_t)r * DUP + DFF + c0) = pack8(o);
        }
    }
}

constexpr int N_PHASES = 25;
__global__ void __launch_bounds__(NTHREADS, 2) fwd_kernel(Args args) {
    extern __shared__ __attribute__((aligned(16))) unsigned char lds_raw[];
    Frame F;
    F.lds = (LAS unsigned char*)lds_raw;
    F.tid = threadIdx.x; F.lane = F.tid & 63; F.wave = __builtin_amdgcn_readfirstlane(F.tid >> 6);
    F.G = gridDim.x; { const int bx = blockIdx.x; F.vcu = (F.G % 8 == 0) ? (bx % 8) * (F.G / 8) + bx / 8 : bx; }
    F.out0 = args.out; F.ws0 = args.ws; F.refresh();
    volatile LAS unsigned* MISC = (volatile LAS unsigned*)(F.lds + MISC_OFF);
    for (int u = F.tid; u < (LDS_BYTES - LDSCTL_OFF) / 4; u += NTHREADS) ((LAS unsigned*)(F.lds + LDSCTL_OFF))[u] = 0u;
    __syncthreads();
#if !MK_PER_PHASE
    XcdBarrier bar = xcd_barrier_post((unsigned*)(F.ws + WS_CTL) + CW_BAR, MISC + 8);
#define GRID_BAR() xcd_barrier(bar)
#else
    (void)MISC;
#define GRID_BAR() do { } while (0)
#endif
    const int lo = args.ph_lo, hi_ph = args.ph_hi;
#define IN(k) (lo <= (k) && (k) < hi_ph)
#define SEAM(k) do { if (IN((k) + 1)) GRID_BAR(); } while (0)
#pragma unroll
    for (int l = 0; l < DEPTH; ++l) {
        const int pb = 12 * l;
        if (IN(pb + 0)) { F.refresh(); phase_convert_weights(F, l); if (l == 0) phase_prep_misc(F); SEAM(pb + 0); }
        if (IN(pb + 1)) { F.refresh(); phase_norm_mod(F, l == 0, F.in[I_N1G] + l * DM, (const float*)(F.ws + WS_MOD) + (size_t)l * 3 * 6144, 0); SEAM(pb + 1); }
        if (IN(pb + 2)) { F.refresh();
            pg8::Gemm g{(const h16*)(F.ws + WS_H), (const h16*)(F.ws + WS_W + W_IN), NTOK, NMAIN, DM, DM}; pg8::StaticOrder S; S.init(NTOK, NMAIN, F.G, (int)blockIdx.x);
            pg8::EpiF16<0> E{(h16*)(F.ws + WS_ZU), NMAIN};
            pg8::gemm_phase<pg8::EpiF16<0>, pg8::StaticOrder, true, true>(F.lds, g, S, E);
            SEAM(pb + 2); }
        if (IN(pb + 3)) { F.refresh();
            phase_qk(F, l);
            for (int u = F.vcu; u < 512; u += F.G) {
                if (u < 256) lru_unit<0>(F, l, (u >> 3) * 256, u & 7, 1, 1, 0, 0, u >> 3);
                else { const int v = u - 256, b = v >> 7, ch = (v >> 3) & 15; lru_unit<1>(F, l, NCTX + b * LSEQ + ch * 256, v & 7, ch == 0, ch == 15, b, ch, 0); }
            }
            SEAM(pb + 3); }
        if (IN(pb + 4)) { F.refresh();
            for (int type = 0; type < 4; ++type) for (int u = F.vcu; u < 256; u += F.G) attn_dispatch(F, l, type, u);
            for (int v = F.vcu; v < 256; v += F.G) { const int b = v >> 7, ch = (v >> 3) & 15; lru_unit<2>(F, l, NCTX + b * LSEQ + ch * 256, v & 7, ch == 0, ch == 15, b, ch, 0); }
            SEAM(pb + 4); }
        if (IN(pb + 5)) { F.refresh();
            pg8::Gemm g{(const h16*)(F.ws + WS_H), (const h16*)(F.ws + WS_W + W_IN) + (size_t)NMAIN * DM, NTOK, NGATE, DM, DM}; pg8::StaticOrder S; S.init(NTOK, NGATE, F.G, (int)blockIdx.x);
            pg8::EpiF16<1> E{(h16*)(F.ws + WS_ZU), NGATE};
            pg8::gemm_phase<pg8::EpiF16<1>, pg8::StaticOrder, true, true>(F.lds, g, S, E);
            SEAM(pb + 5); }
        if (IN(pb + 6)) { F.refresh();
            pg8::StaticOrder S; S.init(NTOK, DM, F.G, (int)blockIdx.x);
            h16* Hb = (h16*)(F.ws + WS_H); const h16* Gb = (const h16*)(F.ws + WS_ZU);
            { pg8::Gemm g{(const h16*)(F.ws + WS_ZU + ZU_OA), (const h16*)(F.ws + WS_W + W_OA), NTOK, DM, 1024, 1024}; pg8::EpiGateMul<0> E{Hb, Gb, 0};
              pg8::gemm_phase<pg8::EpiGateMul<0>, pg8::StaticOrder, true, true>(F.lds, g, S, E); }
            { pg8::Gemm g{(const h16*)(F.ws + WS_ZU + ZU_OB), (const h16*)(F.ws + WS_W + W_OB), NTOK, DM, 512, 512}; pg8::EpiGateMul<1> E{Hb, Gb, 1024};
              pg8::gemm_phase<pg8::EpiGateMul<1>, pg8::StaticOrder, true, true>(F.lds, g, S, E); }
            { pg8::Gemm g{(const h16*)(F.ws + WS_ZU + ZU_OC), (const h16*)(F.ws + WS_W + W_OC), NTOK, DM, 512, 512}; pg8::EpiGateMul<1> E{Hb, Gb, 2048};
              pg8::gemm_phase<pg8::EpiGateMul<1>, pg8::StaticOrder, true, true>(F.lds, g, S, E); }
            SEAM(pb + 6); }
        if (IN(pb + 7)) { F.refresh();
            pg8::Gemm g{(const h16*)(F.ws + WS_H), (const h16*)(F.ws + WS_W + W_OUT), NTOK, DM, DM, DM}; pg8::StaticOrder S; S.init(NTOK, DM, F.G, (int)blockIdx.x);
            pg8::EpiRes E{l == 0 ? F.in[I_XP] : F.out + O_Y, l == 0 ? F.in[I_XS] : F.out + O_Y + (size_t)NCTX * DM, F.out + O_Y, (const float*)(F.ws + WS_MOD) + (size_t)l * 3 * 6144 + 2 * 1024};
            pg8::gemm_phase<pg8::EpiRes, pg8::StaticOrder, true, true>(F.lds, g, S, E);
            SEAM(pb + 7); }
        if (IN(pb + 8)) { F.refresh(); phase_norm_mod(F, 0, F.in[I_N2G] + l * DM, (const float*)(F.ws + WS_MOD) + (size_t)l * 3 * 6144, 3); SEAM(pb + 8); }
        if (IN(pb + 9)) { F.refresh();
            pg8::Gemm g{(const h16*)(F.ws + WS_H), (const h16*)(F.ws + WS_W + W_UP), NTOK, DUP, DM, DM}; pg8::StaticOrder S; S.init(NTOK, DUP, F.G, (int)blockIdx.x);
            pg8::EpiF16<0> E{(h16*)(F.ws + WS_ZU), DUP};
            pg8::gemm_phase<pg8::EpiF16<0>, pg8::StaticOrder, true, true>(F.lds, g, S, E);
            SEAM(pb + 9); }
        if (IN(pb + 10)) { F.refresh(); phase_ffn_act(F, l); SEAM(pb + 10); }
        if (IN(pb + 11)) { F.refresh();
            pg8::Gemm g{(const h16*)(F.ws + WS_ZU) + DFF, (const h16*)(F.ws + WS_W + W_DOWN), NTOK, DM, DFF, DUP}; pg8::StaticOrder S; S.init(NTOK, DM, F.G, (int)blockIdx.x);
            pg8::EpiRes E{F.out + O_Y, F.out + O_Y + (size_t)NCTX * DM, F.out + O_Y, (const float*)(F.ws + WS_MOD) + (size_t)l * 3 * 6144 + 5 * 1024};
            pg8::gemm_phase<pg8::EpiRes, pg8::StaticOrder, true, true>(F.lds, g, S, E);
            SEAM(pb + 11); }
    }
    if (IN(24)) { F.refresh(); phase_final_norm(F); }
#if defined(PROBE_PH)
#ifndef PROBE_N
#define PROBE_N 4
#endif
#ifndef PROBE_SUB
#define PROBE_SUB 0xFF
#endif
    if (IN(24)) {
        const int l = 1;
        for (int rep = 0; rep < PROBE_N; ++rep) {
            GRID_BAR(); F.refresh();
            if (PROBE_PH == 0) { phase_convert_weights(F, l); }
            if (PROBE_PH == 12) { phase_prep_misc(F); }
            if (PROBE_PH == 1) { phase_norm_mod(F, 0, F.in[I_N1G] + l * DM, (const float*)(F.ws + WS_MOD) + (size_t)l * 3 * 6144, 0); }
            if (PROBE_PH == 2) { pg8::Gemm g{(const h16*)(F.ws + WS_H), (const h16*)(F.ws + WS_W + W_IN), NTOK, NMAIN, DM, DM}; pg8::StaticOrder S; S.init(NTOK, NMAIN, F.G, (int)blockIdx.x);
                pg8::EpiF16<0> E{(h16*)(F.ws + WS_ZU), NMAIN}; pg8::gemm_phase<pg8::EpiF16<0>, pg8::StaticOrder, true, true>(F.lds, g, S, E); }
            if (PROBE_PH == 3) {
                if (PROBE_SUB & 1) phase_qk(F, l, false);
                for (int u = F.vcu; u < 512; u += F.G) {
                    if (u < 256) { if (PROBE_SUB & 2) lru_unit<0>(F, l, (u >> 3) * 256, u & 7, 1, 1, 0, 0, u >> 3, false); }
                    else if (PROBE_SUB & 4) { const int v = u - 256, b = v >> 7, ch = (v >> 3) & 15; lru_unit<1>(F, l, NCTX + b * LSEQ + ch * 256, v & 7, ch == 0, ch == 15, b, ch, 0); }
                } }
            if (PROBE_PH == 4) {
                for (int type = 0; type < 4; ++type) if ((PROBE_SUB >> type) & 1) for (int u = F.vcu; u < 256; u += F.G) attn_dispatch(F, l, type, u);
                if (PROBE_SUB & 16) for (int v = F.vcu; v < 256; v += F.G) { const int b = v >> 7, ch = (v >> 3) & 15; lru_unit<2>(F, l, NCTX + b * LSEQ + ch * 256, v & 7, ch == 0, ch == 15, b, ch, 0); } }
            if (PROBE_PH == 5) { pg8::Gemm g{(const h16*)(F.ws + WS_H), (const h16*)(F.ws + WS_W + W_IN) + (size_t)NMAIN * DM, NTOK, NGATE, DM, DM}; pg8::StaticOrder S; S.init(NTOK, NGATE, F.G, (int)blockIdx.x);
                pg8::EpiF16<1> E{(h16*)(F.ws + WS_ZU), NGATE}; pg8::gemm_phase<pg8::EpiF16<1>, pg8::StaticOrder, true, true>(F.lds, g, S, E); }
            if (PROBE_PH == 6) { pg8::StaticOrder S; S.init(NTOK, DM, F.G, (int)blockIdx.x);
                h16* Hb = (h16*)(F.ws + WS_H); const h16* Gb = (const h16*)(F.ws + WS_ZU);
                { pg8::Gemm g{(const h16*)(F.ws + WS_ZU + ZU_OA), (const h16*)(F.ws + WS_W + W_OA), NTOK, DM, 1024, 1024}; pg8::EpiGateMul<0> E{Hb, Gb, 0};
                  pg8::gemm_phase<pg8::EpiGateMul<0>, pg8::StaticOrder, true, true>(F.lds, g, S, E); }
                { pg8::Gemm g{(const h16*)(F.ws + WS_ZU + ZU_OB), (const h16*)(F.ws + WS_W + W_OB), NTOK, DM, 512, 512}; pg8::EpiGateMul<1> E{Hb, Gb, 1024};
                  pg8::gemm_phase<pg8::EpiGateMul<1>, pg8::StaticOrder, true, true>(F.lds, g, S, E); }
                { pg8::Gemm g{(const h16*)(F.ws + WS_ZU + ZU_OC), (const h16*)(F.ws + WS_W + W_OC), NTOK, DM, 512, 512}; pg8::EpiGateMul<1> E{Hb, Gb, 2048};
                  pg8::gemm_phase<pg8::EpiGateMul<1>, pg8::StaticOrder, true, true>(F.lds, g, S, E); } }
            if (PROBE_PH == 7) { pg8::Gemm g{(const h16*)(F.ws + WS_H), (const h16*)(F.ws + WS_W + W_OUT), NTOK, DM, DM, DM}; pg8::StaticOrder S; S.init(NTOK, DM, F.G, (int)blockIdx.x);
                pg8::EpiRes E{F.out + O_Y, F.out + O_Y + (size_t)NCTX * DM, (float*)(F.ws + WS_ZU), (const float*)(F.ws + WS_MOD) + (size_t)l * 3 * 6144 + 2 * 1024};
                pg8::gemm_phase<pg8::EpiRes, pg8::StaticOrder, true, true>(F.lds, g, S, E); }
            if (PROBE_PH == 9) { pg8::Gemm g{(const h16*)(F.ws + WS_H), (const h16*)(F.ws + WS_W + W_UP), NTOK, DUP, DM, DM}; pg8::StaticOrder S; S.init(NTOK, DUP, F.G, (int)blockIdx.x);
                pg8::EpiF16<0> E{(h16*)(F.ws + WS_ZU), DUP}; pg8::gemm_phase<pg8::EpiF16<0>, pg8::StaticOrder, true, true>(F.lds, g, S, E); }
            if (PROBE_PH == 10) { phase_ffn_act(F, l); }
            if (PROBE_PH == 11) { pg8::Gemm g{(const h16*)(F.ws + WS_ZU) + DFF, (const h16*)(F.ws + WS_W + W_DOWN), NTOK, DM, DFF, DUP}; pg8::StaticOrder S; S.init(NTOK, DM, F.G, (int)blockIdx.x);
                pg8::EpiRes E{F.out + O_Y, F.out + O_Y + (size_t)NCTX * DM, (float*)(F.ws + WS_H), (const float*)(F.ws + WS_MOD) + (size_t)l * 3 * 6144 + 5 * 1024};
                pg8::gemm_phase<pg8::EpiRes, pg8::StaticOrder, true, true>(F.lds, g, S, E); }
            if (PROBE_PH == 13) { }
        }
    }
#endif
#undef IN
#undef SEAM
}

extern "C" void kernel_launch(void* const* d_in, const int* in_sizes, int n_in, void* d_out, int out_size, void* d_ws, size_t ws_size, hipStream_t stream) {
    static int grid = 0;
    if (grid == 0) {
        if (n_in != 33 || out_size != (int)O_END || ws_size < WS_END) { fprintf(stderr, "kernel_launch: unexpected shapes: n_in %d out %d ws %zu (need %zu)\n", n_in, out_size, ws_size, (size_t)WS_END); grid = -1; return; }
        int dev = 0, cus = 0;
        if (hipGetDevice(&dev) != hipSuccess || hipDeviceGetAttribute(&cus, hipDeviceAttributeMultiprocessorCount, dev) != hipSuccess) { grid = -1; return; }
        if (hipFuncSetAttribute((const void*)fwd_kernel, hipFuncAttributeMaxDynamicSharedMemorySize, LDS_BYTES) != hipSuccess) { fprintf(stderr, "kernel_launch: hipFuncSetAttribute failed\n"); grid = -1; return; }
        (void)hipGetLastError();
        grid = cus;
    }
    if (grid < 0) return;
    (void)hipMemsetAsync((char*)d_ws + WS_CTL, 0, CTL_ZERO_BYTES, stream);
    Args a{};
    for (int i = 0; i < 33; ++i) a.in[i] = (const float*)d_in[i];
    a.out = (float*)d_out; a.ws = (unsigned char*)d_ws;
#if MK_PER_PHASE
    for (int ph = 0; ph < N_PHASES; ++ph) { a.ph_lo = ph; a.ph_hi = ph + 1; hipLaunchKernelGGL(fwd_kernel, dim3(grid), dim3(NTHREADS), LDS_BYTES, stream, a); }
#else
    a.ph_lo = 0; a.ph_hi = N_PHASES;
    hipLaunchKernelGGL(fwd_kernel, dim3(grid), dim3(NTHREADS), LDS_BYTES, stream, a);
#endif
}
```

Measured before the change: 2.336 ms.

## Tighten LRU scan indexing, lazy-rescale attention softmax, global-address-space pointers

Several independent micro-optimisations. Kernel input and output pointers are now typed as global address space so the compiler can emit global rather than flat loads. The LRU scan precomputes its swizzled LDS offsets, swaps its shuffle for a permlane32 swap, and prefetches old hidden values before the accumulate. The attention inner loop drops the per-tile running-max rescale: it folds the negated max into the MFMA accumulator initialisation and only rescales when row sums exceed a threshold, which carries a risk to fp16 overflow and accuracy. The conv loads become unconditional with clamped indices, and probe-only variant flags are added.

```diff
diff --git a/kernel.hip b/kernel.hip
--- a/kernel.hip
+++ b/kernel.hip
@@ -340,14 +340,15 @@
 struct Args {
     const float* in[33]; float* out; unsigned char* ws; int ph_lo, ph_hi;
 };
-typedef const float* cfp_t;
+typedef const GAS float* cfp_t;
 struct Frame {
     LAS unsigned char* lds;
     int tid, lane, wave, vcu, G;
     const __attribute__((address_space(4))) cfp_t* in; float* out; unsigned char* ws; float* out0; unsigned char* ws0;
+    __device__ __forceinline__ const float* inp(int i) const { return (const float*)in[i]; }
     __device__ __forceinline__ void refresh() { int t = threadIdx.x; asm volatile("" : "+v"(t)); tid = t; lane = t & 63; wave = __builtin_amdgcn_readfirstlane(t >> 6);
         const __attribute__((address_space(4))) cfp_t* p = (const __attribute__((address_space(4))) cfp_t*)__builtin_amdgcn_kernarg_segment_ptr(); asm volatile("" : "+s"(p)); in = p;
-        float* o_ = out0; unsigned char* w_ = ws0; asm volatile("" : "+s"(o_), "+s"(w_)); out = o_; ws = w_; }
+        GAS float* o_ = (GAS float*)out0; GAS unsigned char* w_ = (GAS unsigned char*)ws0; asm volatile("" : "+s"(o_), "+s"(w_)); out = (float*)o_; ws = (unsigned char*)w_; }
 };
 enum { I_XP = 0, I_XS, I_C, I_CKB, I_CVB, I_CKC, I_CVC, I_STATE, I_CCTX, I_N1G, I_N2G, I_WMOD, I_BMOD, I_WIN, I_LCW, I_LCB, I_LWA, I_LBA, I_LWX, I_LBX, I_LAM,
        I_QNG, I_KNG, I_SINK, I_WOA, I_WOB, I_WOC, I_WOUT, I_WUP, I_FCW, I_FCB, I_WDOWN, I_FING };
@@ -373,16 +374,16 @@
     constexpr int NITEMS = IT_IN + IT_OA + 2 * IT_OB + IT_OUT + IT_UP + IT_DOWN + IT_LRU;
     for (int it = gw; it < NITEMS; it += NGW) {
         int r = it;
-        if (r < IT_IN) { transpose_item(F.in[I_WIN] + (size_t)l * DM * DIN, DM, DIN, (h16*)(wb + W_IN), scr, r, F.lane); continue; } r -= IT_IN;
-        if (r < IT_OA) { transpose_item(F.in[I_WOA] + (size_t)l * 1024 * DM, 1024, DM, (h16*)(wb + W_OA), scr, r, F.lane); continue; } r -= IT_OA;
-        if (r < IT_OB) { transpose_item(F.in[I_WOB] + (size_t)l * 512 * DM, 512, DM, (h16*)(wb + W_OB), scr, r, F.lane); continue; } r -= IT_OB;
-        if (r < IT_OB) { transpose_item(F.in[I_WOC] + (size_t)l * 512 * DM, 512, DM, (h16*)(wb + W_OC), scr, r, F.lane); continue; } r -= IT_OB;
-        if (r < IT_OUT) { transpose_item(F.in[I_WOUT] + (size_t)l * DM * DM, DM, DM, (h16*)(wb + W_OUT), scr, r, F.lane); continue; } r -= IT_OUT;
-        if (r < IT_UP) { transpose_item(F.in[I_WUP] + (size_t)l * DM * DUP, DM, DUP, (h16*)(wb + W_UP), scr, r, F.lane); continue; } r -= IT_UP;
-        if (r < IT_DOWN) { transpose_item(F.in[I_WDOWN] + (size_t)l * DFF * DM, DFF, DM, (h16*)(wb + W_DOWN), scr, r, F.lane); continue; } r -= IT_DOWN;
+        if (r < IT_IN) { transpose_item(F.inp(I_WIN) + (size_t)l * DM * DIN, DM, DIN, (h16*)(wb + W_IN), scr, r, F.lane); continue; } r -= IT_IN;
+        if (r < IT_OA) { transpose_item(F.inp(I_WOA) + (size_t)l * 1024 * DM, 1024, DM, (h16*)(wb + W_OA), scr, r, F.lane); continue; } r -= IT_OA;
+        if (r < IT_OB) { transpose_item(F.inp(I_WOB) + (size_t)l * 512 * DM, 512, DM, (h16*)(wb + W_OB), scr, r, F.lane); continue; } r -= IT_OB;
+        if (r < IT_OB) { transpose_item(F.inp(I_WOC) + (size_t)l * 512 * DM, 512, DM, (h16*)(wb + W_OC), scr, r, F.lane); continue; } r -= IT_OB;
+        if (r < IT_OUT) { transpose_item(F.inp(I_WOUT) + (size_t)l * DM * DM, DM, DM, (h16*)(wb + W_OUT), scr, r, F.lane); continue; } r -= IT_OUT;
+        if (r < IT_UP) { transpose_item(F.inp(I_WUP) + (size_t)l * DM * DUP, DM, DUP, (h16*)(wb + W_UP), scr, r, F.lane); continue; } r -= IT_UP;
+        if (r < IT_DOWN) { transpose_item(F.inp(I_WDOWN) + (size_t)l * DFF * DM, DFF, DM, (h16*)(wb + W_DOWN), scr, r, F.lane); continue; } r -= IT_DOWN;
         {
             const int mi = r / IT_LRU1, sub = r % IT_LRU1, dir = mi >> 4, gate = (mi >> 3) & 1, n = mi & 7;
-            const float* src = (gate ? F.in[I_LWX] : F.in[I_LWA]) + ((size_t)((l * 2 + dir) * 8 + n)) * 128 * 128;
+            const float* src = (gate ? F.inp(I_LWX) : F.inp(I_LWA)) + ((size_t)((l * 2 + dir) * 8 + n)) * 128 * 128;
             transpose_item(src, 128, 128, (h16*)(wb + W_LRU) + (size_t)mi * 128 * 128, scr, sub, F.lane);
         }
     }
@@ -395,16 +396,16 @@
         const int l = item / 96, n0 = (item % 96) * 64;
         __syncthreads();
         for (int i = F.tid; i < 3 * 1024; i += NTHREADS) { const int j = i >> 10, k = i & 1023;
-            const float v = j == 0 ? F.in[I_CCTX][k] : F.in[I_C][(j - 1) * 1024 + k]; sil[i] = v * sigmoidf_(v); }
+            const float v = j == 0 ? F.inp(I_CCTX)[k] : F.inp(I_C)[(j - 1) * 1024 + k]; sil[i] = v * sigmoidf_(v); }
         __syncthreads();
-        const float* wp = F.in[I_WMOD] + (size_t)l * DM * 6144 + n0 + F.lane;
+        const float* wp = F.inp(I_WMOD) + (size_t)l * DM * 6144 + n0 + F.lane;
         float a0 = 0.f, a1 = 0.f, a2 = 0.f;
         const int kb = F.wave * 128;
 #pragma unroll 8
         for (int k = 0; k < 128; ++k) { const float w = wp[(size_t)(kb + k) * 6144]; a0 += w * sil[kb + k]; a1 += w * sil[1024 + kb + k]; a2 += w * sil[2048 + kb + k]; }
         part[(F.wave * 3 + 0) * 64 + F.lane] = a0; part[(F.wave * 3 + 1) * 64 + F.lane] = a1; part[(F.wave * 3 + 2) * 64 + F.lane] = a2;
         __syncthreads();
-        if (F.tid < 192) { const int j = F.tid >> 6, c = F.tid & 63; float s = F.in[I_BMOD][l * 6144 + n0 + c];
+        if (F.tid < 192) { const int j = F.tid >> 6, c = F.tid & 63; float s = F.inp(I_BMOD)[l * 6144 + n0 + c];
 #pragma unroll
             for (int w = 0; w < 8; ++w) s += part[(w * 3 + j) * 64 + c];
             mod[((size_t)l * 3 + j) * 6144 + n0 + c] = s; }
@@ -416,12 +417,12 @@
         const float ang = (float)pos * inv; rope[2 * i] = cosf(ang); rope[2 * i + 1] = sinf(ang); }
     h16* cache = (h16*)(F.ws + WS_CACHE);
     for (int i = gt; i < 4 * 131072 / 4; i += NGT) { const int kind = i / 32768, e = (i % 32768) * 4;
-        const float* src = kind == 0 ? F.in[I_CKB] : kind == 1 ? F.in[I_CVB] : kind == 2 ? F.in[I_CKC] : F.in[I_CVC];
+        const float* src = kind == 0 ? F.inp(I_CKB) : kind == 1 ? F.inp(I_CVB) : kind == 2 ? F.inp(I_CKC) : F.inp(I_CVC);
         const f32x4 v = *(const f32x4*)(src + e); u32x2 w; w.x = pk_h2(v[0], v[1]); w.y = pk_h2(v[2], v[3]); *(u32x2*)(cache + (size_t)kind * 131072 + e) = w; }
 }
 
 __device__ __forceinline__ const float* xrow_ptr(const Frame& F, int layer_src_is_input, int row) {
-    if (layer_src_is_input) return row < NCTX ? F.in[I_XP] + (size_t)row * DM : F.in[I_XS] + (size_t)(row - NCTX) * DM;
+    if (layer_src_is_input) return row < NCTX ? F.inp(I_XP) + (size_t)row * DM : F.inp(I_XS) + (size_t)(row - NCTX) * DM;
     return F.out + O_Y + (size_t)row * DM;
 }
 __device__ __forceinline__ void phase_norm_mod(Frame& F, int from_input, const float* g, const float* mod_l, int shift_chunk) {
@@ -448,7 +449,7 @@
     const int gw = F.vcu * NWAVES + F.wave, NGW = F.G * NWAVES;
     f32x4 gg[4];
 #pragma unroll
-    for (int j = 0; j < 4; ++j) gg[j] = *(const f32x4*)(F.in[I_FING] + F.lane * 4 + 256 * j);
+    for (int j = 0; j < 4; ++j) gg[j] = *(const f32x4*)(F.inp(I_FING) + F.lane * 4 + 256 * j);
     for (int row = gw; row < NTOK; row += NGW) {
         f32x4* xr = (f32x4*)(F.out + O_Y + (size_t)row * DM) + F.lane;
         f32x4 v[4]; float s = 0.f;
@@ -464,7 +465,7 @@
     const int gw = F.vcu * NWAVES + F.wave, NGW = F.G * NWAVES, lane = F.lane;
     h16* Z = (h16*)(F.ws + WS_ZU);
     const float* rope = (const float*)(F.ws + WS_ROPE);
-    const float* qg = F.in[I_QNG] + l * 64; const float* kg = F.in[I_KNG] + l * 64;
+    const float* qg = F.inp(I_QNG) + l * 64; const float* kg = F.inp(I_KNG) + l * 64;
     const int hl = lane & 7, hc0 = hl * 8;
     float qgv[8], kgv[8];
 #pragma unroll
@@ -529,15 +530,15 @@
 #pragma unroll
         for (int ks = 0; ks < 8; ++ks) { Br[ks] = *(const h16x8*)(wr_ + 16 * ks); Bi[ks] = *(const h16x8*)(wi_ + 16 * ks); }
     }
-    const float ba = F.in[I_LBA][(size_t)(l * 2 + DIR) * DLRU + C], bx = F.in[I_LBX][(size_t)(l * 2 + DIR) * DLRU + C];
-    const float lam = F.in[I_LAM][(size_t)(l * 2 + DIR) * DLRU + C];
+    const float ba = F.inp(I_LBA)[(size_t)(l * 2 + DIR) * DLRU + C], bx = F.inp(I_LBX)[(size_t)(l * 2 + DIR) * DLRU + C];
+    const float lam = F.inp(I_LAM)[(size_t)(l * 2 + DIR) * DLRU + C];
     const float sp = (-lam > 20.f) ? -lam : log1pf(expf(-lam));
     const float k8 = -8.0f * sp * LOG2E;
     const float nba = -LOG2E * ba, nbx = -LOG2E * bx;
     float H = 0.f, aggP = 1.f;
     if (MODE == 2) {
         const float* agg = (const float*)(F.ws + WS_AGG);
-        H = F.in[I_STATE][(size_t)((lat_b * 2 + l) * 2 + DIR) * DLRU + C];
+        H = F.inp(I_STATE)[(size_t)((lat_b * 2 + l) * 2 + DIR) * DLRU + C];
         float ap[15], au[15];
 #pragma unroll
         for (int k = 0; k < 15; ++k) { const int ch = DIR == 0 ? k : 15 - k; const bool use = DIR == 0 ? (ch < lat_chunk) : (ch > lat_chunk);
@@ -545,12 +546,18 @@
 #pragma unroll
         for (int k = 0; k < 15; ++k) H = ap[k] * H + au[k];
     }
-    const int xoff = (cb * 32 + r32) * 2;
-    const int xch = cb * 4 + (r32 >> 3), xel = (r32 & 7) * 2; (void)xoff;
+    const int xch = cb * 4 + (r32 >> 3), xel = (r32 & 7) * 2;
+    int lo8[8];
+#pragma unroll
+    for (int ci = 0; ci < 8; ++ci) { const int c = (ci & 3) + 8 * (ci >> 2); lo8[ci] = (((xch ^ (4 * hi)) ^ c) << 4) + xel + (4 * hi) * 256; }
+#define LOFF(rn) (lo8s[((rn) & 3) + 4 * (((rn) >> 2) & 1)] + (8 * ((rn) >> 2) + ((rn) & 3)) * 256)
 #pragma unroll 1
     for (int step = 0; step < 8; ++step) {
         if (step == 4) __syncthreads();
         const int rb = DIR == 0 ? step : 7 - step;
+        int lo8s[8];
+#pragma unroll
+        for (int ci = 0; ci < 8; ++ci) lo8s[ci] = lo8[ci] + rb * 8192;
         f32x16 ar = {}, ai = {};
 #pragma unroll
         for (int ks = 0; ks < 8; ++ks) {
@@ -561,8 +568,7 @@
         float an[16], un[16];
 #pragma unroll
         for (int r = 0; r < 16; ++r) {
-            const int tk = rb * 32 + 8 * (r >> 2) + 4 * hi + (r & 3);
-            const float xv = (float)*(const LAS h16*)(img + tk * 256 + ((xch ^ (tk & 15)) << 4) + xel);
+            const float xv = (float)*(const LAS h16*)(img + LOFF(r));
             const float rr = fast_rcp(1.0f + fast_exp2(__builtin_fmaf(ar[r], -LOG2E, nba)));
             const float ii = fast_rcp(1.0f + fast_exp2(__builtin_fmaf(ai[r], -LOG2E, nbx)));
             const float av = fast_exp2(k8 * rr);
@@ -571,66 +577,64 @@
         }
 #define SA(r) (DIR ? an[15 - (r)] : an[(r)])
 #define SU(r) (DIR ? un[15 - (r)] : un[(r)])
-        float P[4], U[4];
+        float Pe[4], Ue[4], Po[4], Uo[4];
 #pragma unroll
         for (int g = 0; g < 4; ++g) {
             float p = 1.f, uu = 0.f;
 #pragma unroll
             for (int i = 0; i < 4; ++i) { uu = SA(4 * g + i) * uu + SU(4 * g + i); p *= SA(4 * g + i); }
-            P[g] = p; U[g] = uu;
-        }
-        float PP[4], UP[4];
-#pragma unroll
-        for (int g = 0; g < 4; ++g) { PP[g] = __shfl_xor(P[g], 32); UP[g] = __shfl_xor(U[g], 32); }
+            const auto sp_ = __builtin_amdgcn_permlane32_swap(__float_as_uint(p), __float_as_uint(p), false, false);
+            const auto su_ = __builtin_amdgcn_permlane32_swap(__float_as_uint(uu), __float_as_uint(uu), false, false);
+            Pe[g] = __uint_as_float(sp_[DIR]); Po[g] = __uint_as_float(sp_[1 - DIR]); Ue[g] = __uint_as_float(su_[DIR]); Uo[g] = __uint_as_float(su_[1 - DIR]);
+        }
         float Hs[4];
         {
             float h = H;
 #pragma unroll
-            for (int s2 = 0; s2 < 8; ++s2) {
-                const int g = s2 >> 1; const int sh = s2 & 1;
-                const float p = (sh == hm) ? P[g] : PP[g], uu = (sh == hm) ? U[g] : UP[g];
-                if (sh == hm) Hs[g] = h;
-                h = p * h + uu;
-            }
+            for (int g = 0; g < 4; ++g) { const float he = h; h = Pe[g] * h + Ue[g]; const float ho = h; h = Po[g] * h + Uo[g]; Hs[g] = hm ? ho : he; }
             H = h;
         }
         if (MODE == 1) { float p = 1.f;
 #pragma unroll
-            for (int g = 0; g < 4; ++g) p *= P[g] * PP[g];
+            for (int g = 0; g < 4; ++g) p *= Pe[g] * Po[g];
             aggP *= p; }
         if (MODE != 1) {
 #pragma unroll
             for (int g = 0; g < 4; ++g) { float h = Hs[g];
+                float old[4];
+#pragma unroll
+                for (int i = 0; i < 4; ++i) old[i] = (float)*(const LAS h16*)(hx + LOFF(DIR ? 15 - (4 * g + i) : (4 * g + i)));
 #pragma unroll
                 for (int i = 0; i < 4; ++i) { const int r = 4 * g + i; h = SA(r) * h + SU(r);
-                    const int rn = DIR ? 15 - r : r;
-                    const int tk = rb * 32 + 8 * (rn >> 2) + 4 * hi + (rn & 3);
-                    LAS h16* hp = (LAS h16*)(hx + tk * 256 + ((xch ^ (tk & 15)) << 4) + xel);
-                    if (step < 4) *hp = (h16)h; else *hp = (h16)(h + (float)*hp); } }
+                    const float o = step < 4 ? 0.f : old[i];
+                    *(LAS h16*)(hx + LOFF(DIR ? 15 - r : r)) = (h16)(h + o); } }
         }
 #undef SA
 #undef SU
     }
+#undef LOFF
     if (MODE == 0 && hi == 0 && write_out) F.out[O_LRU + (size_t)((ctx_b * 2 + l) * 2 + DIR) * DLRU + C] = H;
     if (MODE == 1 && hi == 0) { float* agg = (float*)(F.ws + WS_AGG) + ((size_t)((lat_b * 16 + lat_chunk) * 2 + DIR) * DLRU + C) * 2; agg[0] = aggP; agg[1] = H; }
 }
 template <int MODE>
-__device__ __forceinline__ void lru_unit(Frame& F, int l, int row0, int n, int seq_first, int seq_last, int lat_b, int lat_chunk, int ctx_b, bool write_out = true) {
+__device__ __forceinline__ void lru_unit(Frame& F, int l, int row0, int n, int seq_first, int seq_last, int lat_b, int lat_chunk, int ctx_b, bool write_out = true, int pv = 0) {
     LAS unsigned char* img = F.lds; LAS unsigned char* hx = F.lds + 65536;
     const h16* Z = (const h16*)(F.ws + WS_ZU);
     const int tid = F.tid;
     __syncthreads();
-    {
+    if (!(pv & 1)) {
         const int cc = tid & 15, tg = tid >> 4; const int ch0 = n * 128 + cc * 8;
         float w0[8], w1[8], w2[8], w3[8], bb[8];
-        const float* cw = F.in[I_LCW] + (size_t)l * 4 * DLRU + ch0; const float* cb = F.in[I_LCB] + (size_t)l * DLRU + ch0;
+        const float* cw = F.inp(I_LCW) + (size_t)l * 4 * DLRU + ch0; const float* cb = F.inp(I_LCB) + (size_t)l * DLRU + ch0;
 #pragma unroll
         for (int j = 0; j < 8; ++j) { w0[j] = cw[j]; w1[j] = cw[DLRU + j]; w2[j] = cw[2 * DLRU + j]; w3[j] = cw[3 * DLRU + j]; bb[j] = cb[j]; }
         const int t0 = tg * 8;
         u32x4 raw[11];
 #pragma unroll
         for (int i = 0; i < 11; ++i) { const int t = t0 - 2 + i; const bool ok = (t >= 0 || !seq_first) && (t < 256 || !seq_last);
-            raw[i] = ok ? *(const u32x4*)(Z + (size_t)(row0 + t) * NMAIN + C_XA + ch0) : (u32x4){0u, 0u, 0u, 0u}; }
+            const int tc = ok ? t : (t < 0 ? 0 : 255);
+            const u32x4 v = *(const u32x4*)(Z + (size_t)(row0 + tc) * NMAIN + C_XA + ch0);
+            raw[i].x = ok ? v.x : 0u; raw[i].y = ok ? v.y : 0u; raw[i].z = ok ? v.z : 0u; raw[i].w = ok ? v.w : 0u; }
         float xm2[8], xm1[8], x0[8], xp1[8];
         unpack8(raw[0], xm2); unpack8(raw[1], xm1); unpack8(raw[2], x0);
 #pragma unroll
@@ -646,9 +650,11 @@
     }
     __syncthreads();
     const int dir = F.wave >> 2, cb = F.wave & 3;
+    if (!(pv & 2)) {
     if (dir == 0) lru_scan<MODE, 0>(F, l, row0, n, lat_b, lat_chunk, ctx_b, write_out, cb);
     else          lru_scan<MODE, 1>(F, l, row0, n, lat_b, lat_chunk, ctx_b, write_out, cb);
-    if (MODE != 1) {
+    }
+    if (MODE != 1 && !(pv & 4)) {
         __syncthreads();
         h16* OA = (h16*)(F.ws + WS_ZU + ZU_OA);
 #pragma unroll
@@ -692,8 +698,12 @@
     __syncthreads();
     *(LAS u32x4*)(lds + kdst) = kreg; *(LAS u32x4*)(lds + 16384 + vdst) = vreg;
     __syncthreads();
-    float m_run, l_run;
-    if (D.sink) { m_run = D.sink[head] * LOG2E; l_run = hi == 0 ? 1.f : 0.f; } else { m_run = -1e30f; l_run = 0.f; }
+    float mhat, l_run;
+    const bool has_sink = D.sink != nullptr;
+    if (has_sink) { mhat = D.sink[head] * LOG2E; l_run = hi == 0 ? 1.f : 0.f; } else { mhat = 0.f; l_run = 0.f; }
+    f32x16 negm;
+#pragma unroll
+    for (int r = 0; r < 16; ++r) negm[r] = -mhat;
     f32x16 o0 = {}, o1 = {};
     LAS float* wsf = (LAS float*)(lds + 32768) + wave * 64;
     const int kfoff = r32 * 128;
@@ -704,14 +714,14 @@
         const int buf = j & 1;
         if (j + 1 < NT) { kreg = *(const u32x4*)ktile_ptr(j + 1, krow, kch * 8, false); vreg = *(const u32x4*)ktile_ptr(j + 1, vrow, vcol, true); }
         LAS unsigned char* Kb = lds + buf * 8192; LAS unsigned char* Vb = lds + 16384 + buf * 8192;
-        f32x16 p0 = {}, p1 = {};
+        f32x16 p0, p1;
 #pragma unroll
         for (int d0 = 0; d0 < 4; ++d0) {
             const int co = ((2 * d0 + hi) ^ ksw) << 4;
             const h16x8 k0 = *(const LAS h16x8*)(Kb + kfoff + co);
             const h16x8 k1 = *(const LAS h16x8*)(Kb + 4096 + kfoff + co);
-            p0 = __builtin_amdgcn_mfma_f32_32x32x16_f16(k0, qr[d0], p0, 0, 0, 0);
-            p1 = __builtin_amdgcn_mfma_f32_32x32x16_f16(k1, qr[d0], p1, 0, 0, 0);
+            p0 = __builtin_amdgcn_mfma_f32_32x32x16_f16(k0, qr[d0], d0 == 0 ? negm : p0, 0, 0, 0);
+            p1 = __builtin_amdgcn_mfma_f32_32x32x16_f16(k1, qr[d0], d0 == 0 ? negm : p1, 0, 0, 0);
         }
         if (D.windowed && j >= D.nc) {
             const int kb0 = (D.zt0 + (j - D.nc)) * 64 + 4 * hi;
@@ -721,21 +731,36 @@
                 if (d0_ > 128 || d0_ < -128) p0[r] = -1e30f;
                 if (d1_ > 128 || d1_ < -128) p1[r] = -1e30f; }
         }
-        float mx = fmaxf(p0[0], p1[0]);
-#pragma unroll
-        for (int r = 1; r < 16; ++r) mx = fmaxf(mx, fmaxf(p0[r], p1[r]));
-        mx = fmaxf(mx, __shfl_xor(mx, 32));
-        const float m_new = fmaxf(m_run, mx);
-        const float alpha = fast_exp2(m_run - m_new);
-        m_run = m_new;
+        if (j == 0) {
+            float mx = fmaxf(p0[0], p1[0]);
+#pragma unroll
+            for (int r = 1; r < 16; ++r) mx = fmaxf(mx, fmaxf(p0[r], p1[r]));
+            mx = fmaxf(mx, __shfl_xor(mx, 32));
+            const float dl = has_sink ? fmaxf(mx, 0.f) : mx;
+#pragma unroll
+            for (int r = 0; r < 16; ++r) { p0[r] -= dl; p1[r] -= dl; }
+            mhat += dl; if (has_sink) l_run *= fast_exp2(-dl);
+#pragma unroll
+            for (int r = 0; r < 16; ++r) negm[r] = -mhat;
+        }
         float rs = 0.f;
 #pragma unroll
-        for (int r = 0; r < 16; ++r) { p0[r] = fast_exp2(p0[r] - m_new); p1[r] = fast_exp2(p1[r] - m_new); rs += p0[r] + p1[r]; }
-        l_run = l_run * alpha + rs;
-        if (hi == 0) wsf[r32] = alpha;
-        LDS_WAIT();
-#pragma unroll
-        for (int r = 0; r < 16; ++r) { const float f = wsf[(r & 3) + 8 * (r >> 2) + 4 * hi]; o0[r] *= f; o1[r] *= f; }
+        for (int r = 0; r < 16; ++r) { p0[r] = fast_exp2(p0[r]); p1[r] = fast_exp2(p1[r]); rs += p0[r] + p1[r]; }
+        if (__builtin_expect(__any(rs > 256.f), 0)) {
+            const float rsm = fmaxf(rs, __shfl_xor(rs, 32));
+            const float dl = rsm > 256.f ? ceilf(__builtin_log2f(rsm)) : 0.f;
+            const float f = fast_exp2(-dl);
+#pragma unroll
+            for (int r = 0; r < 16; ++r) { p0[r] *= f; p1[r] *= f; }
+            rs *= f; l_run *= f; mhat += dl;
+#pragma unroll
+            for (int r = 0; r < 16; ++r) negm[r] = -mhat;
+            if (hi == 0) wsf[r32] = f;
+            LDS_WAIT();
+#pragma unroll
+            for (int r = 0; r < 16; ++r) { const float g = wsf[(r & 3) + 8 * (r >> 2) + 4 * hi]; o0[r] *= g; o1[r] *= g; }
+        }
+        l_run += rs;
         u32x4 pw[4];
         pw[0] = (u32x4){pk_h2(p0[0], p0[1]), pk_h2(p0[2], p0[3]), pk_h2(p0[4], p0[5]), pk_h2(p0[6], p0[7])};
         pw[1] = (u32x4){pk_h2(p0[8], p0[9]), pk_h2(p0[10], p0[11]), pk_h2(p0[12], p0[13]), pk_h2(p0[14], p0[15])};
@@ -786,7 +811,7 @@
         const int b = u >> 3, kvh = (u >> 2) & 1, qb = u & 3;
         row_seq0 = (size_t)b * SEQ; D.kvh = kvh; D.q0 = qb * 64; D.zt0 = 0; D.nz = 4;
     }
-    if (isC) D.sink = F.in[I_SINK] + l * 8;
+    if (isC) D.sink = F.inp(I_SINK) + l * 8;
     D.Kz = Z + row_seq0 * NMAIN + kcol + D.kvh * 64; D.Vz = Z + row_seq0 * NMAIN + vcol + D.kvh * 64;
     attn_unit(F, D, Z + row_seq0 * NMAIN + qcol, Obase + row_seq0 * 512);
 }
@@ -800,7 +825,7 @@
         const bool first = (r0 < NCTX) ? ((r0 & 255) == 0) : (((r0 - NCTX) & (LSEQ - 1)) == 0);
         const bool last = (r0 < NCTX) ? (((r0 + 64) & 255) == 0) : ((((r0 + 64) - NCTX) & (LSEQ - 1)) == 0);
         float w0[8], w1[8], w2[8], bb[8];
-        const float* cw = F.in[I_FCW] + (size_t)l * 3 * DFF + c0; const float* cb = F.in[I_FCB] + (size_t)l * DFF + c0;
+        const float* cw = F.inp(I_FCW) + (size_t)l * 3 * DFF + c0; const float* cb = F.inp(I_FCB) + (size_t)l * DFF + c0;
 #pragma unroll
         for (int j = 0; j < 8; ++j) { w0[j] = cw[j]; w1[j] = cw[DFF + j]; w2[j] = cw[2 * DFF + j]; bb[j] = cb[j]; }
         float gp[8], gc[8], gn[8];
@@ -848,7 +873,7 @@
     for (int l = 0; l < DEPTH; ++l) {
         const int pb = 12 * l;
         if (IN(pb + 0)) { F.refresh(); phase_convert_weights(F, l); if (l == 0) phase_prep_misc(F); SEAM(pb + 0); }
-        if (IN(pb + 1)) { F.refresh(); phase_norm_mod(F, l == 0, F.in[I_N1G] + l * DM, (const float*)(F.ws + WS_MOD) + (size_t)l * 3 * 6144, 0); SEAM(pb + 1); }
+        if (IN(pb + 1)) { F.refresh(); phase_norm_mod(F, l == 0, F.inp(I_N1G) + l * DM, (const float*)(F.ws + WS_MOD) + (size_t)l * 3 * 6144, 0); SEAM(pb + 1); }
         if (IN(pb + 2)) { F.refresh();
             pg8::Gemm g{(const h16*)(F.ws + WS_H), (const h16*)(F.ws + WS_W + W_IN), NTOK, NMAIN, DM, DM}; pg8::StaticOrder S; S.init(NTOK, NMAIN, F.G, (int)blockIdx.x);
             pg8::EpiF16<0> E{(h16*)(F.ws + WS_ZU), NMAIN};
@@ -882,10 +907,10 @@
             SEAM(pb + 6); }
         if (IN(pb + 7)) { F.refresh();
             pg8::Gemm g{(const h16*)(F.ws + WS_H), (const h16*)(F.ws + WS_W + W_OUT), NTOK, DM, DM, DM}; pg8::StaticOrder S; S.init(NTOK, DM, F.G, (int)blockIdx.x);
-            pg8::EpiRes E{l == 0 ? F.in[I_XP] : F.out + O_Y, l == 0 ? F.in[I_XS] : F.out + O_Y + (size_t)NCTX * DM, F.out + O_Y, (const float*)(F.ws + WS_MOD) + (size_t)l * 3 * 6144 + 2 * 1024};
+            pg8::EpiRes E{l == 0 ? F.inp(I_XP) : F.out + O_Y, l == 0 ? F.inp(I_XS) : F.out + O_Y + (size_t)NCTX * DM, F.out + O_Y, (const float*)(F.ws + WS_MOD) + (size_t)l * 3 * 6144 + 2 * 1024};
             pg8::gemm_phase<pg8::EpiRes, pg8::StaticOrder, true, true>(F.lds, g, S, E);
             SEAM(pb + 7); }
-        if (IN(pb + 8)) { F.refresh(); phase_norm_mod(F, 0, F.in[I_N2G] + l * DM, (const float*)(F.ws + WS_MOD) + (size_t)l * 3 * 6144, 3); SEAM(pb + 8); }
+        if (IN(pb + 8)) { F.refresh(); phase_norm_mod(F, 0, F.inp(I_N2G) + l * DM, (const float*)(F.ws + WS_MOD) + (size_t)l * 3 * 6144, 3); SEAM(pb + 8); }
         if (IN(pb + 9)) { F.refresh();
             pg8::Gemm g{(const h16*)(F.ws + WS_H), (const h16*)(F.ws + WS_W + W_UP), NTOK, DUP, DM, DM}; pg8::StaticOrder S; S.init(NTOK, DUP, F.G, (int)blockIdx.x);
             pg8::EpiF16<0> E{(h16*)(F.ws + WS_ZU), DUP};
@@ -906,13 +931,16 @@
 #ifndef PROBE_SUB
 #define PROBE_SUB 0xFF
 #endif
+#ifndef PROBE_VAR
+#define PROBE_VAR 0
+#endif
     if (IN(24)) {
         const int l = 1;
         for (int rep = 0; rep < PROBE_N; ++rep) {
             GRID_BAR(); F.refresh();
             if (PROBE_PH == 0) { phase_convert_weights(F, l); }
             if (PROBE_PH == 12) { phase_prep_misc(F); }
-            if (PROBE_PH == 1) { phase_norm_mod(F, 0, F.in[I_N1G] + l * DM, (const float*)(F.ws + WS_MOD) + (size_t)l * 3 * 6144, 0); }
+            if (PROBE_PH == 1) { phase_norm_mod(F, 0, F.inp(I_N1G) + l * DM, (const float*)(F.ws + WS_MOD) + (size_t)l * 3 * 6144, 0); }
             if (PROBE_PH == 2) { pg8::Gemm g{(const h16*)(F.ws + WS_H), (const h16*)(F.ws + WS_W + W_IN), NTOK, NMAIN, DM, DM}; pg8::StaticOrder S; S.init(NTOK, NMAIN, F.G, (int)blockIdx.x);
                 pg8::EpiF16<0> E{(h16*)(F.ws + WS_ZU), NMAIN}; pg8::gemm_phase<pg8::EpiF16<0>, pg8::StaticOrder, true, true>(F.lds, g, S, E); }
             if (PROBE_PH == 3) {
@@ -923,7 +951,7 @@
                 } }
             if (PROBE_PH == 4) {
                 for (int type = 0; type < 4; ++type) if ((PROBE_SUB >> type) & 1) for (int u = F.vcu; u < 256; u += F.G) attn_dispatch(F, l, type, u);
-                if (PROBE_SUB & 16) for (int v = F.vcu; v < 256; v += F.G) { const int b = v >> 7, ch = (v >> 3) & 15; lru_unit<2>(F, l, NCTX + b * LSEQ + ch * 256, v & 7, ch == 0, ch == 15, b, ch, 0); } }
+                if (PROBE_SUB & 16) for (int v = F.vcu; v < 256; v += F.G) { const int b = v >> 7, ch = (v >> 3) & 15; lru_unit<2>(F, l, NCTX + b * LSEQ + ch * 256, v & 7, ch == 0, ch == 15, b, ch, 0, true, PROBE_VAR); } }
             if (PROBE_PH == 5) { pg8::Gemm g{(const h16*)(F.ws + WS_H), (const h16*)(F.ws + WS_W + W_IN) + (size_t)NMAIN * DM, NTOK, NGATE, DM, DM}; pg8::StaticOrder S; S.init(NTOK, NGATE, F.G, (int)blockIdx.x);
                 pg8::EpiF16<1> E{(h16*)(F.ws + WS_ZU), NGATE}; pg8::gemm_phase<pg8::EpiF16<1>, pg8::StaticOrder, true, true>(F.lds, g, S, E); }
             if (PROBE_PH == 6) { pg8::StaticOrder S; S.init(NTOK, DM, F.G, (int)blockIdx.x);
```

Result: no change. 2.308 ms (-1.2%).
